# Kernel tuning notes

Hardware: AMD Instinct MI355X
Metric: run time of the kernel (lower is better)

Reference implementation:

```python
"""Hybrid bidirectional encoder trunk with parallel head groups (Hymba-style), run for two request batches.

Each layer:
  h = RMSNorm(x)
  p = h @ W_in  (one combined projection whose columns are partitioned among three mixers)
    mixer A (short gated conv, D/4 channels):   gB * conv3_centred(gC * xA)
    mixer B (differential attention, D/2 width): (softmax(q1 k1^T) - lambda softmax(q2 k2^T)) v, sub-RMSNorm, *(1-lambda_init)
    mixer C (chunked spatial-gating MLP, D/4):   u * (W_s RMSNorm(v) + b) within 128-token chunks, per head group
  x = x + concat(A, B, C) @ W_out
  x = x + relu(RMSNorm(x) @ W_up)^2 @ W_down
Inputs:  x_prompt (BATCH, SEQ, D_MODEL), x_sample (DEC_BATCH, DEC_SEQ, D_MODEL), per-layer weights stacked on a leading DEPTH axis.
Outputs: (y_prompt (BATCH, SEQ, D_MODEL), y_sample (DEC_BATCH, DEC_SEQ, D_MODEL)).
"""
import math
import jax, jax.numpy as jnp
from jax import lax

D_MODEL = 2048
BATCH = 2
SEQ = 4096
DEPTH = 2
DEC_BATCH = 2
DEC_SEQ = 16384

CONV_CH = D_MODEL // 4
CONV_WIDTH = 3
ATT_HD = 64
ATT_VD = 2 * ATT_HD
ATT_WIDTH = D_MODEL // 2
ATT_HEADS = ATT_WIDTH // ATT_VD
ATT_QK = ATT_HEADS * 2 * ATT_HD
ROT_DIM = ATT_HD // 4
ROPE_THETA = 500000.0
Q_BLOCK = 128
MLP_WIDTH = D_MODEL // 4
CHUNK = 128
MLP_HD = 128
MLP_HEADS = MLP_WIDTH // MLP_HD
D_FF = 4 * D_MODEL
EPS = 1e-6
SPLIT_SIZES = (CONV_CH, CONV_CH, CONV_CH, ATT_QK, ATT_QK, ATT_WIDTH, MLP_WIDTH, MLP_WIDTH)
IN_WIDTH = 3 * CONV_CH + 2 * ATT_QK + ATT_WIDTH + 2 * MLP_WIDTH
MIX_WIDTH = CONV_CH + ATT_WIDTH + MLP_WIDTH


def rms_norm(x, g):
    xf = x.astype(jnp.float32)
    y = xf * lax.rsqrt(jnp.mean(xf * xf, axis=-1, keepdims=True) + EPS)
    return (y * g.astype(jnp.float32)).astype(x.dtype)


def rope_tables(s):
    inv = ROPE_THETA ** (-jnp.arange(0, ROT_DIM, 2, dtype=jnp.float32) / ROT_DIM)
    ang = jnp.arange(s, dtype=jnp.float32)[:, None] * inv[None, :]
    return jnp.cos(ang), jnp.sin(ang)


def apply_partial_rope(x, cos, sin):
    half = ROT_DIM // 2
    xf = x.astype(jnp.float32)
    x1 = xf[..., :half]
    x2 = xf[..., half:ROT_DIM]
    c = cos[None, :, None, None, :]
    s = sin[None, :, None, None, :]
    out = jnp.concatenate([x1 * c - x2 * s, x2 * c + x1 * s, xf[..., ROT_DIM:]], axis=-1)
    return out.astype(x.dtype)


def short_conv_mixer(xa, gb, gc, w_conv):
    z = gc * xa
    zp = jnp.pad(z, ((0, 0), (1, 1), (0, 0)))
    conv = w_conv[0] * zp[:, :-2] + w_conv[1] * zp[:, 1:-1] + w_conv[2] * zp[:, 2:]
    return gb * conv


def diff_attention(q, k, v, lam, g_subln, lambda_init):
    b, s = q.shape[0], q.shape[1]
    nb = s // Q_BLOCK
    qb = q.reshape(b, nb, Q_BLOCK, ATT_HEADS, 2, ATT_HD).swapaxes(0, 1)
    scale = ATT_HD ** -0.5

    def block(qblk):
        sc = jnp.einsum('bqhcd,bkhcd->bhcqk', qblk, k).astype(jnp.float32) * scale
        p = jax.nn.softmax(sc, axis=-1)
        a = p[:, :, 0] - lam * p[:, :, 1]
        return jnp.einsum('bhqk,bkhe->bqhe', a.astype(v.dtype), v)

    o = lax.map(block, qb)
    o = o.swapaxes(0, 1).reshape(b, s, ATT_HEADS, ATT_VD)
    o = rms_norm(o, g_subln) * (1.0 - lambda_init)
    return o.reshape(b, s, ATT_WIDTH)


def chunk_spatial_gating(u, v, w_s, b_s, g_v):
    b, s, _ = u.shape
    n = s // CHUNK
    vn = rms_norm(v.reshape(b, n, CHUNK, MLP_HEADS, MLP_HD), g_v)
    mixed = jnp.einsum('hqp,bnphd->bnqhd', w_s, vn) + b_s.T[None, None, :, :, None]
    return u * mixed.reshape(b, s, MLP_WIDTH)


def encoder_layer(x, l, cos, sin, norm1_g, w_in, conv_w, q_norm_g, k_norm_g,
                  lam_q1, lam_k1, lam_q2, lam_k2, subln_g, sgu_norm_g, sgu_w, sgu_b,
                  w_out, norm2_g, w_up, w_down):
    b, s, _ = x.shape
    h = rms_norm(x, norm1_g[l])
    proj = h @ w_in[l]
    points = []
    acc = 0
    for sz in SPLIT_SIZES[:-1]:
        acc += sz
        points.append(acc)
    a_x, a_b, a_c, q, k, v, c_u, c_v = jnp.split(proj, points, axis=-1)

    out_a = short_conv_mixer(a_x, a_b, a_c, conv_w[l])

    q = q.reshape(b, s, ATT_HEADS, 2, ATT_HD)
    k = k.reshape(b, s, ATT_HEADS, 2, ATT_HD)
    v = v.reshape(b, s, ATT_HEADS, ATT_VD)
    q = apply_partial_rope(rms_norm(q, q_norm_g[l]), cos, sin)
    k = apply_partial_rope(rms_norm(k, k_norm_g[l]), cos, sin)
    lambda_init = 0.8 - 0.6 * math.exp(-0.3 * l)
    lam = (jnp.exp(jnp.sum(lam_q1[l].astype(jnp.float32) * lam_k1[l].astype(jnp.float32)))
           - jnp.exp(jnp.sum(lam_q2[l].astype(jnp.float32) * lam_k2[l].astype(jnp.float32)))
           + lambda_init)
    out_b = diff_attention(q, k, v, lam, subln_g[l], lambda_init)

    out_c = chunk_spatial_gating(jax.nn.gelu(c_u), jax.nn.gelu(c_v), sgu_w[l], sgu_b[l], sgu_norm_g[l])

    mixed = jnp.concatenate([out_a, out_b, out_c], axis=-1)
    x = x + mixed @ w_out[l]

    h2 = rms_norm(x, norm2_g[l])
    x = x + jnp.square(jax.nn.relu(h2 @ w_up[l])) @ w_down[l]
    return x


def run_trunk(x, norm1_g, w_in, conv_w, q_norm_g, k_norm_g, lam_q1, lam_k1, lam_q2, lam_k2,
              subln_g, sgu_norm_g, sgu_w, sgu_b, w_out, norm2_g, w_up, w_down):
    cos, sin = rope_tables(x.shape[1])
    for l in range(DEPTH):
        x = encoder_layer(x, l, cos, sin, norm1_g, w_in, conv_w, q_norm_g, k_norm_g,
                          lam_q1, lam_k1, lam_q2, lam_k2, subln_g, sgu_norm_g, sgu_w, sgu_b,
                          w_out, norm2_g, w_up, w_down)
    return x


def setup_inputs(seed: int = 0) -> dict:
    key = jax.random.key(seed)
    ks = jax.random.split(key, 20)
    f32 = jnp.float32

    def nrm(k, shape, scale):
        return jax.random.normal(k, shape, f32) * scale

    def gain(k, shape):
        return 1.0 + 0.02 * jax.random.normal(k, shape, f32)

    return {
        "x_prompt": nrm(ks[0], (BATCH, SEQ, D_MODEL), 1.0),
        "x_sample": nrm(ks[1], (DEC_BATCH, DEC_SEQ, D_MODEL), 1.0),
        "norm1_g": gain(ks[2], (DEPTH, D_MODEL)),
        "w_in": nrm(ks[3], (DEPTH, D_MODEL, IN_WIDTH), D_MODEL ** -0.5),
        "conv_w": nrm(ks[4], (DEPTH, CONV_WIDTH, CONV_CH), CONV_WIDTH ** -0.5),
        "q_norm_g": gain(ks[5], (DEPTH, ATT_HD)),
        "k_norm_g": gain(ks[6], (DEPTH, ATT_HD)),
        "lam_q1": nrm(ks[7], (DEPTH, ATT_HD), 0.1),
        "lam_k1": nrm(ks[8], (DEPTH, ATT_HD), 0.1),
        "lam_q2": nrm(ks[9], (DEPTH, ATT_HD), 0.1),
        "lam_k2": nrm(ks[10], (DEPTH, ATT_HD), 0.1),
        "subln_g": gain(ks[11], (DEPTH, ATT_VD)),
        "sgu_norm_g": gain(ks[12], (DEPTH, MLP_HD)),
        "sgu_w": nrm(ks[13], (DEPTH, MLP_HEADS, CHUNK, CHUNK), CHUNK ** -0.5),
        "sgu_b": 1.0 + nrm(ks[14], (DEPTH, MLP_HEADS, CHUNK), 0.01),
        "w_out": nrm(ks[15], (DEPTH, MIX_WIDTH, D_MODEL), MIX_WIDTH ** -0.5),
        "norm2_g": gain(ks[16], (DEPTH, D_MODEL)),
        "w_up": nrm(ks[17], (DEPTH, D_MODEL, D_FF), D_MODEL ** -0.5),
        "w_down": nrm(ks[18], (DEPTH, D_FF, D_MODEL), D_FF ** -0.5),
    }


def reference(x_prompt, x_sample, norm1_g, w_in, conv_w, q_norm_g, k_norm_g, lam_q1, lam_k1,
              lam_q2, lam_k2, subln_g, sgu_norm_g, sgu_w, sgu_b, w_out, norm2_g, w_up, w_down):
    y_prompt = run_trunk(x_prompt, norm1_g, w_in, conv_w, q_norm_g, k_norm_g, lam_q1, lam_k1,
                         lam_q2, lam_k2, subln_g, sgu_norm_g, sgu_w, sgu_b, w_out, norm2_g,
                         w_up, w_down)
    y_sample = run_trunk(x_sample, norm1_g, w_in, conv_w, q_norm_g, k_norm_g, lam_q1, lam_k1,
                         lam_q2, lam_k2, subln_g, sgu_norm_g, sgu_w, sgu_b, w_out, norm2_g,
                         w_up, w_down)
    return (y_prompt, y_sample)
```

## Files before the change

kernel.hip:

```cpp
#include <hip/hip_runtime.h>
#include <hip/hip_cooperative_groups.h>
#include <hip/hip_bf16.h>
#include <cstdio>
#include <cstdint>
namespace cg = cooperative_groups;
namespace pg8 {
#define PG8_LAS __attribute__((address_space(3)))
typedef unsigned short bf16_t;
typedef short bf16x8 __attribute__((ext_vector_type(8)));
typedef float f32x4 __attribute__((ext_vector_type(4)));
typedef unsigned u32x4 __attribute__((ext_vector_type(4)));
constexpr int BM = 256, BK = 64, HALF = 128, HTB = HALF * BK * 2  , STAGE_BYTES = 8 * HTB, NXCD = 8, WGM = 8;

__host__ __device__ __forceinline__ int lds_byte(int r, int c) { const int st = (r >> 4) * 2 + (c >> 5), rr = r & 15, cc = c & 31, ob = rr * 64 + cc * 2; return st * 1024 + (ob ^ (((ob >> 9) & 1) << 5)); }
__host__ __device__ __forceinline__ void stage_rc(int b, int& R, int& C) { const int st = b / 1024, sb = b % 1024, swz = sb ^ (((sb >> 9) & 1) << 5); R = (st >> 1) * 16 + swz / 64; C = (st & 1) * 32 + (swz % 64) / 2; }
__host__ __device__ __forceinline__ int perm32(int rho) { const int n = rho >> 4, i = rho & 15; return 8 * (i >> 2) + 4 * n + (i & 3); }

struct Unit { int pm, pn; };
struct Gemm { const bf16_t* A; const bf16_t* Bt; int M, N, K; };

struct StaticOrder {
    int nM, nN, nwg, G, c;
    __host__ __device__ void init(int M, int N, int G_, int c_) { nM = M / BM; nN = N / BM; nwg = nM * nN; G = G_; c = c_; }
    __host__ __device__ bool next(int i, Unit& u) const {
        const long L = (long)i * G + c; if (L >= nwg) return false;
        int wgid = (int)L; { const int q = nwg / NXCD, r = nwg % NXCD, xcd = wgid % NXCD, off = wgid / NXCD; wgid = (xcd < r ? xcd * (q + 1) : r * (q + 1) + (xcd - r) * q) + off; }
        const int nig = WGM * nN, gid = wgid / nig, fm = gid * WGM, gsz = (nM - fm) < WGM ? (nM - fm) : WGM;
        u.pm = fm + ((wgid % nig) % gsz); u.pn = (wgid % nig) / gsz; return true;
    }
    __device__ __forceinline__ void a_ready(const Unit&) const {}
    __device__ __forceinline__ void done(const Unit&) const {}
};

__device__ __forceinline__ unsigned cvt_pk_bf16(float lo, float hi) { unsigned r; asm volatile("v_cvt_pk_bf16_f32 %0, %1, %2" : "=v"(r) : "v"(lo), "v"(hi)); return r; }
typedef float f32x2 __attribute__((ext_vector_type(2)));
typedef unsigned u32x2 __attribute__((ext_vector_type(2)));
template <int ACT> struct EpiBf16 {
    static constexpr bool PERM = true, AFTER_DRAIN = false;
    bf16_t* O; int ldc;
    __device__ __forceinline__ void operator()(const f32x4 (&acc)[2][2][4][2], const Unit& u, int wr, int wc, int fr, int fq) const {
        const int row0 = u.pm * BM + wr * 64 + fr; const int col0 = u.pn * BM + wc * 32 + 8 * fq;
#pragma unroll
        for (int ai = 0; ai < 2; ++ai)
#pragma unroll
            for (int m = 0; m < 4; ++m) { bf16_t* rowp = O + (size_t)(row0 + ai * HALF + m * 16) * ldc + col0;
#pragma unroll
                for (int bj = 0; bj < 2; ++bj) { f32x4 v0 = acc[ai][bj][m][0], v1 = acc[ai][bj][m][1];
                    if (ACT == 2) {
#pragma unroll
                        for (int e = 0; e < 4; ++e) { float a = fmaxf(v0[e], 0.f), b = fmaxf(v1[e], 0.f); v0[e] = a * a; v1[e] = b * b; } }
                    u32x4 w; w.x = cvt_pk_bf16(v0[0], v0[1]); w.y = cvt_pk_bf16(v0[2], v0[3]); w.z = cvt_pk_bf16(v1[0], v1[1]); w.w = cvt_pk_bf16(v1[2], v1[3]);
                    *(u32x4*)(rowp + bj * HALF) = w; } }
    }
};
struct EpiResF32 {
    static constexpr bool PERM = false, AFTER_DRAIN = false;
    const float* res_lo; const float* res_hi; int split_pm; float* out; int ldc;
    __device__ __forceinline__ void operator()(const f32x4 (&acc)[2][2][4][2], const Unit& u, int wr, int wc, int fr, int fq) const {
        const float* rbase = (u.pm < split_pm) ? res_lo : (res_hi - (size_t)split_pm * BM * ldc);
        const int col0 = u.pn * BM + wc * 32 + 4 * fq;
#pragma unroll
        for (int ai = 0; ai < 2; ++ai)
#pragma unroll
            for (int m = 0; m < 4; ++m) { const size_t off = (size_t)(u.pm * BM + ai * HALF + wr * 64 + m * 16 + fr) * ldc + col0;
#pragma unroll
                for (int bj = 0; bj < 2; ++bj)
#pragma unroll
                    for (int n = 0; n < 2; ++n) { const f32x4 bs = *(const f32x4*)(rbase + off + bj * HALF + n * 16); *(f32x4*)(out + off + bj * HALF + n * 16) = bs + acc[ai][bj][m][n]; }
                asm volatile("" ::: "memory"); }
    }
};
template <class Epi, class Sched, bool ALIGN_EPI = false, bool SP2 = false>
__device__ __forceinline__ void gemm_phase(PG8_LAS unsigned char* lds, const Gemm g, const Sched& S, const Epi& E) {
    int tid = threadIdx.x; asm volatile("" : "+v"(tid));
    const int wid = __builtin_amdgcn_readfirstlane(tid >> 6), lane = tid & 63, wr = wid >> 2, wc = wid & 3, fr = lane & 15, fq = lane >> 4;
    const int K = g.K, nt = K / BK;
    unsigned voffA[2], voffB[2];
#pragma unroll
    for (int i = 0; i < 2; ++i) { int R, C; stage_rc(tid * 16 + i * 8192, R, C); const int Rb = Epi::PERM ? ((R & ~31) + perm32(R & 31)) : R;
        voffA[i] = (unsigned)(R * K + C) * 2u; voffB[i] = (unsigned)(Rb * K + C) * 2u; }
    const size_t kstep = (size_t)(BK * 2);
    const size_t hstep = (size_t)HALF * K * 2;
    const size_t tstep = 2 * hstep;
    const unsigned ldsw = (unsigned)wid * 1024u;
    const int aoff = lds_byte(wr * 64 + fr, fq * 8), boff = lds_byte(wc * 32 + fr, fq * 8);
#define PG8_SA(b, h) (((b) * 2 + (h)) * HTB)
#define PG8_SB(b, h) ((4 + (b) * 2 + (h)) * HTB)
#define PG8_STAGE(bufoff, gbase, voff) do { _Pragma("unroll") for (int _i = 0; _i < 2; ++_i) \
        __builtin_amdgcn_global_load_lds((const unsigned*)((const char*)(gbase) + (voff)[_i]), (PG8_LAS unsigned*)(lds + (bufoff) + ldsw + _i * 8192), 16, 0, 0); } while (0)
#define PG8_LDA(dst, b, h) do { _Pragma("unroll") for (int m = 0; m < 4; ++m) _Pragma("unroll") for (int k = 0; k < 2; ++k) dst[m][k] = *(const PG8_LAS bf16x8*)(lds + PG8_SA(b, h) + aoff + m * 2048 + k * 1024); } while (0)
#define PG8_LDB(dst, b, h) do { _Pragma("unroll") for (int n = 0; n < 2; ++n) _Pragma("unroll") for (int k = 0; k < 2; ++k) dst[n][k] = *(const PG8_LAS bf16x8*)(lds + PG8_SB(b, h) + boff + n * 2048 + k * 1024); } while (0)
#define PG8_MMA(ai, bj, At, Bt) do { __builtin_amdgcn_s_setprio(1); _Pragma("unroll") for (int m = 0; m < 4; ++m) _Pragma("unroll") for (int n = 0; n < 2; ++n) _Pragma("unroll") for (int k = 0; k < 2; ++k) \
        acc[ai][bj][m][n] = __builtin_amdgcn_mfma_f32_16x16x32_bf16(Bt[n][k], At[m][k], acc[ai][bj][m][n], 0, 0, 0); __builtin_amdgcn_s_setprio(0); } while (0)
#define PG8_WAIT_V(n) asm volatile("s_waitcnt vmcnt(" #n ")" ::: "memory")
#define PG8_WAIT_L(n) asm volatile("s_waitcnt lgkmcnt(" #n ")" ::: "memory")
#define PG8_BAR __builtin_amdgcn_s_barrier()
#define PG8_SCHED __builtin_amdgcn_sched_barrier(0)
    Unit cur, nxt; int ui = 0;
    if (!S.next(0, cur)) return;
    f32x4 acc[2][2][4][2];
#pragma unroll
    for (int a = 0; a < 2; ++a)
#pragma unroll
        for (int b = 0; b < 2; ++b)
#pragma unroll
            for (int m = 0; m < 4; ++m)
#pragma unroll
                for (int n = 0; n < 2; ++n) acc[a][b][m][n] = (f32x4){0.f, 0.f, 0.f, 0.f};
    bf16x8 At[4][2], B0[2][2], B1[2][2];
    const char* cA = (const char*)g.A + (size_t)cur.pm * tstep; const char* cB = (const char*)g.Bt + (size_t)cur.pn * tstep;
    S.a_ready(cur);
    if constexpr (SP2) {
        PG8_STAGE(PG8_SB(0, 0), cB, voffB); PG8_STAGE(PG8_SB(0, 1), cB + hstep, voffB); PG8_STAGE(PG8_SA(0, 0), cA, voffA); PG8_STAGE(PG8_SA(0, 1), cA + hstep, voffA);
        if (wr == 1) PG8_BAR;
        PG8_WAIT_V(2); PG8_BAR;
        PG8_STAGE(PG8_SB(1, 0), cB + kstep, voffB); PG8_STAGE(PG8_SA(1, 0), cA + kstep, voffA); PG8_STAGE(PG8_SB(1, 1), cB + hstep + kstep, voffB);
        PG8_WAIT_V(6); PG8_BAR;
    } else {
        PG8_STAGE(PG8_SB(0, 0), cB, voffB); PG8_STAGE(PG8_SA(0, 0), cA, voffA); PG8_STAGE(PG8_SB(0, 1), cB + hstep, voffB); PG8_STAGE(PG8_SA(0, 1), cA + hstep, voffA);
        if (wr == 1) PG8_BAR;
        PG8_WAIT_V(4); PG8_BAR;
        PG8_STAGE(PG8_SB(1, 0), cB + kstep, voffB); PG8_STAGE(PG8_SA(1, 0), cA + kstep, voffA); PG8_STAGE(PG8_SB(1, 1), cB + hstep + kstep, voffB);
        PG8_WAIT_V(6); PG8_BAR;
    }
    for (;;) {
        const bool has_next = S.next(ui + 1, nxt);
        const char* nA = has_next ? (const char*)g.A + (size_t)nxt.pm * tstep : cA; const char* nB = has_next ? (const char*)g.Bt + (size_t)nxt.pn * tstep : cB;
        for (int t = 0; t < nt; t += 2) {
            const bool last = (t == nt - 2);
            const char* a1 = cA + (size_t)(t + 1) * kstep;
            const char* a2 = last ? nA : cA + (size_t)(t + 2) * kstep; const char* b2 = last ? nB : cB + (size_t)(t + 2) * kstep;
            const char* a3 = a2 + kstep; const char* b3 = b2 + kstep;
            if (last && has_next) S.a_ready(nxt);
            if constexpr (SP2) {
            PG8_LDB(B0, 0, 0); PG8_LDB(B1, 0, 1); PG8_SCHED; PG8_LDA(At, 0, 0); PG8_STAGE(PG8_SA(1, 1), a1 + hstep, voffA);
            PG8_WAIT_V(8); PG8_WAIT_L(0); PG8_BAR; PG8_MMA(0, 0, At, B0); PG8_MMA(0, 1, At, B1); PG8_BAR; PG8_SCHED;
            PG8_LDA(At, 0, 1); PG8_STAGE(PG8_SB(0, 0), b2, voffB); PG8_STAGE(PG8_SB(0, 1), b2 + hstep, voffB); PG8_STAGE(PG8_SA(0, 0), a2, voffA);
            PG8_WAIT_V(8); PG8_WAIT_L(0); PG8_BAR; PG8_MMA(1, 0, At, B0); PG8_MMA(1, 1, At, B1); PG8_BAR; PG8_SCHED;
            PG8_LDB(B0, 1, 0); PG8_LDB(B1, 1, 1); PG8_SCHED; PG8_LDA(At, 1, 0); PG8_STAGE(PG8_SA(0, 1), a2 + hstep, voffA);
            PG8_WAIT_V(8); PG8_WAIT_L(0); PG8_BAR; PG8_MMA(0, 0, At, B0); PG8_MMA(0, 1, At, B1); PG8_BAR; PG8_SCHED;
            PG8_LDA(At, 1, 1); PG8_STAGE(PG8_SB(1, 0), b3, voffB); PG8_STAGE(PG8_SB(1, 1), b3 + hstep, voffB); PG8_STAGE(PG8_SA(1, 0), a3, voffA);
            PG8_WAIT_V(8); PG8_WAIT_L(0); PG8_BAR; PG8_MMA(1, 0, At, B0); PG8_MMA(1, 1, At, B1); PG8_BAR; PG8_SCHED;
            } else {
            PG8_LDB(B0, 0, 0); PG8_SCHED; PG8_LDA(At, 0, 0); PG8_STAGE(PG8_SA(1, 1), a1 + hstep, voffA);
            PG8_WAIT_L(8); PG8_BAR; PG8_WAIT_L(0); PG8_MMA(0, 0, At, B0); PG8_BAR; PG8_SCHED;
            PG8_LDB(B1, 0, 1); PG8_STAGE(PG8_SB(0, 0), b2, voffB);
            PG8_BAR; PG8_WAIT_L(0); PG8_MMA(0, 1, At, B1); PG8_BAR;
            PG8_LDA(At, 0, 1); PG8_STAGE(PG8_SA(0, 0), a2, voffA);
            PG8_BAR; PG8_WAIT_L(0); PG8_MMA(1, 0, At, B0); PG8_BAR; PG8_SCHED;
            PG8_STAGE(PG8_SB(0, 1), b2 + hstep, voffB);
            PG8_WAIT_V(6); PG8_BAR; PG8_MMA(1, 1, At, B1); PG8_BAR;
            PG8_LDB(B0, 1, 0); PG8_SCHED; PG8_LDA(At, 1, 0); PG8_STAGE(PG8_SA(0, 1), a2 + hstep, voffA);
            PG8_WAIT_L(8); PG8_BAR; PG8_WAIT_L(0); PG8_MMA(0, 0, At, B0); PG8_BAR; PG8_SCHED;
            PG8_LDB(B1, 1, 1); PG8_STAGE(PG8_SB(1, 0), b3, voffB);
            PG8_BAR; PG8_WAIT_L(0); PG8_MMA(0, 1, At, B1); PG8_BAR;
            PG8_LDA(At, 1, 1); PG8_STAGE(PG8_SA(1, 0), a3, voffA);
            PG8_BAR; PG8_WAIT_L(0); PG8_MMA(1, 0, At, B0); PG8_BAR; PG8_SCHED;
            PG8_STAGE(PG8_SB(1, 1), b3 + hstep, voffB);
            PG8_WAIT_V(6); PG8_BAR; PG8_MMA(1, 1, At, B1); PG8_BAR;
            }
        }
        if constexpr (ALIGN_EPI) { if (wr == 0) PG8_BAR; }
        if constexpr (!Epi::AFTER_DRAIN) { E(acc, cur, wr, wc, fr, fq); S.done(cur); }
        if (!has_next) break;
#pragma unroll
        for (int a = 0; a < 2; ++a)
#pragma unroll
            for (int b = 0; b < 2; ++b)
#pragma unroll
                for (int m = 0; m < 4; ++m)
#pragma unroll
                    for (int n = 0; n < 2; ++n) acc[a][b][m][n] = (f32x4){0.f, 0.f, 0.f, 0.f};
        cur = nxt; cA = nA; cB = nB; ++ui;
        if constexpr (ALIGN_EPI) { if (wr == 1) PG8_BAR; }
    }
    PG8_WAIT_V(0);
    if constexpr (!ALIGN_EPI) { if (wr == 0) PG8_BAR; }
    PG8_BAR;
    if constexpr (Epi::AFTER_DRAIN) { E.fused(acc, cur, wr, wc, fr, fq, lds, wid, lane); S.done(cur); }
#undef PG8_SA
#undef PG8_SB
#undef PG8_STAGE
#undef PG8_LDA
#undef PG8_LDB
#undef PG8_MMA
#undef PG8_WAIT_V
#undef PG8_WAIT_L
#undef PG8_BAR
#undef PG8_SCHED
}
}

#ifndef PROBE_REP_ATT
#define PROBE_REP_ATT 1
#endif
#ifndef PROBE_REP_UP
#define PROBE_REP_UP 1
#endif
#ifndef PROBE_XSYNC
#define PROBE_XSYNC 0
#endif
#ifndef PHM
#define PHM 127
#endif
#ifndef MK_SINGLE
#define MK_SINGLE 1
#endif
constexpr int DM = 2048, MP = 8192, M_ALL = 40960, SEQ_P = 4096, SEQ_S = 16384, INW = 5632, DFF = 8192, NLAYER = 2;
constexpr int OFF_AX = 0, OFF_AB = 512, OFF_AC = 1024, OFF_Q = 1536, OFF_K = 2560, OFF_V = 3584, OFF_CU = 4608, OFF_CV = 5120;
constexpr int MIX_A = 0, MIX_B = 512, MIX_C = 1536;
constexpr float EPS = 1e-6f;
constexpr float C2 = 0.18033688011112042f;
constexpr size_t MiB = 1u << 20;
constexpr size_t WS_WT = 1 * MiB, WT_LAYER = 94 * MiB, WT_IN = 0, WT_OUT = 22 * MiB, WT_UP = 30 * MiB, WT_DN = 62 * MiB;
constexpr size_t WS_XN = 190 * MiB, WS_H = 352 * MiB, WS_PROJ = 352 * MiB, WS_MIX = 792 * MiB, WS_END = 992 * MiB;
static_assert(WS_WT + 2 * WT_LAYER <= WS_XN && WS_XN + (size_t)M_ALL * DM * 2 <= WS_H && WS_PROJ + (size_t)M_ALL * INW * 2 <= WS_MIX && WS_MIX + (size_t)M_ALL * DM * 2 <= WS_END && WS_H + (size_t)M_ALL * DFF * 2 <= WS_END, "ws map");
constexpr int NWAVES = 8, LDS_BYTES = 147456;

typedef unsigned short bf16;
typedef unsigned v4u __attribute__((ext_vector_type(4)));
typedef unsigned v2u __attribute__((ext_vector_type(2)));
typedef float f32x4 __attribute__((ext_vector_type(4)));
#define DI __device__ __forceinline__

DI unsigned pk2(float lo, float hi) { return pg8::cvt_pk_bf16(lo, hi); }
DI float bflo(unsigned u) { return __uint_as_float(u << 16); }
DI float bfhi(unsigned u) { return __uint_as_float(u & 0xffff0000u); }
DI float wave_sum(float v) {
#pragma unroll
    for (int o = 1; o < 64; o <<= 1) v += __shfl_xor(v, o);
    return v;
}
DI float wave_max(float v) {
#pragma unroll
    for (int o = 1; o < 64; o <<= 1) v = fmaxf(v, __shfl_xor(v, o));
    return v;
}
DI float gelu_tanh(float x) {
    const float z = x * (0.7978845608028654f + 0.035677408136300125f * x * x);
    const float e = __builtin_amdgcn_exp2f(-2.8853900817779268f * z);
    return x * __builtin_amdgcn_rcpf(1.0f + e);
}

DI void transpose_item(const float* W, int K, int N, bf16* WT, float* scr, int item, int lane) {
    const int nblk = N / 32, kb = item / nblk, nb = item % nblk, k0 = 64 * kb, n0 = 32 * nb;
#pragma unroll 32
    for (int i = 0; i < 32; ++i) { const int kk = 2 * i + (lane >> 5); scr[kk * 33 + (lane & 31)] = W[(size_t)(k0 + kk) * N + n0 + (lane & 31)]; }
    asm volatile("s_waitcnt lgkmcnt(0)" ::: "memory");
    const int c = lane & 7;
#pragma unroll
    for (int j = 0; j < 4; ++j) { const int n = (lane >> 3) + 8 * j; const float* s = scr + (8 * c) * 33 + n;
        v4u o; o.x = pk2(s[0 * 33], s[1 * 33]); o.y = pk2(s[2 * 33], s[3 * 33]); o.z = pk2(s[4 * 33], s[5 * 33]); o.w = pk2(s[6 * 33], s[7 * 33]);
        *(v4u*)(WT + (size_t)(n0 + n) * K + k0 + 8 * c) = o; }
    asm volatile("s_waitcnt lgkmcnt(0)" ::: "memory");
}
DI void norm_row(const float* xrow, const float* g, bf16* orow, int lane) {
    const f32x4* xr = (const f32x4*)xrow + lane; const f32x4* gr = (const f32x4*)g + lane;
    f32x4 v[8]; float s = 0.f;
#pragma unroll
    for (int j = 0; j < 8; ++j) { v[j] = xr[64 * j]; s += (v[j].x * v[j].x + v[j].y * v[j].y) + (v[j].z * v[j].z + v[j].w * v[j].w); }
    const float rstd = 1.0f / sqrtf(wave_sum(s) * (1.f / DM) + EPS);
    v2u* o8 = (v2u*)orow + lane;
#pragma unroll
    for (int j = 0; j < 8; ++j) { const f32x4 gg = gr[64 * j]; v2u w; w.x = pk2(v[j].x * rstd * gg.x, v[j].y * rstd * gg.y); w.y = pk2(v[j].z * rstd * gg.z, v[j].w * rstd * gg.w); o8[64 * j] = w; }
}

__constant__ double ROPE_INV[8] = {1.0, 0.19392274474868576, 0.03760603093086393, 0.007292664737217109, 0.001414213562373095, 0.0002742481756762073, 5.318295896944988e-05, 1.031338537721246e-05};
DI void qk_row(bf16* P, int row, int pos, const float* qg, const float* kg, int lane) {
    bf16* p = P + (size_t)row * INW + OFF_Q + lane * 32;
    v4u raw[4];
#pragma unroll
    for (int i = 0; i < 4; ++i) raw[i] = *(const v4u*)(p + 8 * i);
    float x[32];
#pragma unroll
    for (int i = 0; i < 4; ++i) { x[8 * i + 0] = bflo(raw[i].x); x[8 * i + 1] = bfhi(raw[i].x); x[8 * i + 2] = bflo(raw[i].y); x[8 * i + 3] = bfhi(raw[i].y);
        x[8 * i + 4] = bflo(raw[i].z); x[8 * i + 5] = bfhi(raw[i].z); x[8 * i + 6] = bflo(raw[i].w); x[8 * i + 7] = bfhi(raw[i].w); }
    float ss = 0.f;
#pragma unroll
    for (int i = 0; i < 32; ++i) ss += x[i] * x[i];
    ss += __shfl_xor(ss, 1);
    const float rstd = 1.0f / sqrtf(ss * (1.f / 64.f) + EPS);
    const bool isq = lane < 32; const int half = lane & 1;
    const float* g = (isq ? qg : kg) + half * 32;
#pragma unroll
    for (int i = 0; i < 8; ++i) { const f32x4 gg = *(const f32x4*)(g + 4 * i); x[4 * i] *= rstd * gg.x; x[4 * i + 1] *= rstd * gg.y; x[4 * i + 2] *= rstd * gg.z; x[4 * i + 3] *= rstd * gg.w; }
    const double t = (double)pos * ROPE_INV[lane & 7] * 0.15915494309189535;
    const float fr = (float)(t - rint(t));
    const float cs = __builtin_amdgcn_cosf(fr), sn = __builtin_amdgcn_sinf(fr);
#pragma unroll
    for (int i = 0; i < 8; ++i) { const float c = __shfl(cs, i), s = __shfl(sn, i);
        if (half == 0) { const float a = x[i], b = x[i + 8]; x[i] = a * c - b * s; x[i + 8] = b * c + a * s; } }
    const float sc = isq ? C2 : 1.0f;
#pragma unroll
    for (int i = 0; i < 4; ++i) { v4u w; w.x = pk2(x[8 * i] * sc, x[8 * i + 1] * sc); w.y = pk2(x[8 * i + 2] * sc, x[8 * i + 3] * sc); w.z = pk2(x[8 * i + 4] * sc, x[8 * i + 5] * sc); w.w = pk2(x[8 * i + 6] * sc, x[8 * i + 7] * sc);
        *(v4u*)(p + 8 * i) = w; }
}
DI void unpack8(const v4u r, float* x) { x[0] = bflo(r.x); x[1] = bfhi(r.x); x[2] = bflo(r.y); x[3] = bfhi(r.y); x[4] = bflo(r.z); x[5] = bfhi(r.z); x[6] = bflo(r.w); x[7] = bfhi(r.w); }
DI void conv_row(const bf16* P, bf16* MIX, int row, int pos, int S, const float* cw, int lane) {
    const bf16* p = P + (size_t)row * INW + lane * 8;
    const v4u z4 = {0u, 0u, 0u, 0u};
    const v4u xa0 = *(const v4u*)(p + OFF_AX), gc0 = *(const v4u*)(p + OFF_AC), gb0 = *(const v4u*)(p + OFF_AB);
    const v4u xam = pos > 0 ? *(const v4u*)(p - INW + OFF_AX) : z4, gcm = pos > 0 ? *(const v4u*)(p - INW + OFF_AC) : z4;
    const v4u xap = pos < S - 1 ? *(const v4u*)(p + INW + OFF_AX) : z4, gcp = pos < S - 1 ? *(const v4u*)(p + INW + OFF_AC) : z4;
    float a0[8], c0[8], b0[8], am[8], cm[8], ap[8], cp[8];
    unpack8(xa0, a0); unpack8(gc0, c0); unpack8(gb0, b0); unpack8(xam, am); unpack8(gcm, cm); unpack8(xap, ap); unpack8(gcp, cp);
    float w0[8], w1[8], w2[8];
#pragma unroll
    for (int i = 0; i < 2; ++i) { const f32x4 a = *(const f32x4*)(cw + lane * 8 + 4 * i), b = *(const f32x4*)(cw + 512 + lane * 8 + 4 * i), c = *(const f32x4*)(cw + 1024 + lane * 8 + 4 * i);
        w0[4 * i] = a.x; w0[4 * i + 1] = a.y; w0[4 * i + 2] = a.z; w0[4 * i + 3] = a.w; w1[4 * i] = b.x; w1[4 * i + 1] = b.y; w1[4 * i + 2] = b.z; w1[4 * i + 3] = b.w;
        w2[4 * i] = c.x; w2[4 * i + 1] = c.y; w2[4 * i + 2] = c.z; w2[4 * i + 3] = c.w; }
    float o[8];
#pragma unroll
    for (int j = 0; j < 8; ++j) o[j] = b0[j] * (w0[j] * (cm[j] * am[j]) + w1[j] * (c0[j] * a0[j]) + w2[j] * (cp[j] * ap[j]));
    v4u w; w.x = pk2(o[0], o[1]); w.y = pk2(o[2], o[3]); w.z = pk2(o[4], o[5]); w.w = pk2(o[6], o[7]);
    *(v4u*)(MIX + (size_t)row * DM + MIX_A + lane * 8) = w;
}

namespace att {
using bf16x8 = __attribute__((ext_vector_type(8))) short;
using s16x4  = __attribute__((ext_vector_type(4))) short;
using f32x16 = __attribute__((ext_vector_type(16))) float;
using u32x4  = __attribute__((ext_vector_type(4))) unsigned;
constexpr int KVBLK = 64;
constexpr int SHM_V = 16384, SHM_K = 16384, SCR_OFF = 98304;
#define KSWZ(row, colB) ((row) * 256 + ((colB) ^ (((row) & 7) << 4)))
#define SBAR() __builtin_amdgcn_sched_barrier(0)
DI int crow(int r, int hi) { return (r & 3) + 8 * (r >> 2) + 4 * hi; }
DI unsigned cvtpk(float lo, float hi) { unsigned r; asm volatile("v_cvt_pk_bf16_f32 %0, %1, %2" : "=v"(r) : "v"(lo), "v"(hi)); return r; }
DI int v_st(int k, int c) { const int kk = (k & ~0xC) | ((k & 4) << 1) | ((k & 8) >> 1); return ((kk >> 3) * 4 + (c >> 5)) * 512 + ((kk & 7) * 32 + (c & 31)) * 2; }
DI int v_rd_base(int lane) { return ((lane & 3) << 3) | (((lane >> 2) & 3) << 6) | (((lane >> 4) & 1) << 5) | (((lane >> 5) & 1) << 8); }
constexpr int v_rd_off(int d0, int ks, int half) { return d0 * 512 + ks * 4096 + half * 2048; }
template <int OFF> DI s16x4 tr_read(int vb) { s16x4 r; asm volatile("ds_read_b64_tr_b16 %0, %1 offset:%2" : "=&v"(r) : "v"(vb), "i"(OFF) : "memory"); return r; }
template <int D0> DI void pv_one(f32x16& od, int vb, bf16x8 pa0, bf16x8 pa1, bf16x8 pa2, bf16x8 pa3) {
  const s16x4 l0 = tr_read<v_rd_off(D0, 0, 0)>(vb), h0 = tr_read<v_rd_off(D0, 0, 1)>(vb), l1 = tr_read<v_rd_off(D0, 1, 0)>(vb), h1 = tr_read<v_rd_off(D0, 1, 1)>(vb);
  const s16x4 l2 = tr_read<v_rd_off(D0, 2, 0)>(vb), h2 = tr_read<v_rd_off(D0, 2, 1)>(vb), l3 = tr_read<v_rd_off(D0, 3, 0)>(vb), h3 = tr_read<v_rd_off(D0, 3, 1)>(vb);
  asm volatile("s_waitcnt lgkmcnt(0)" ::: "memory"); SBAR();
#define PK(L, H) (bf16x8){L[0], L[1], L[2], L[3], H[0], H[1], H[2], H[3]}
  od = __builtin_amdgcn_mfma_f32_32x32x16_bf16(pa0, PK(l0, h0), od, 0, 0, 0);
  od = __builtin_amdgcn_mfma_f32_32x32x16_bf16(pa1, PK(l1, h1), od, 0, 0, 0);
  od = __builtin_amdgcn_mfma_f32_32x32x16_bf16(pa2, PK(l2, h2), od, 0, 0, 0);
  od = __builtin_amdgcn_mfma_f32_32x32x16_bf16(pa3, PK(l3, h3), od, 0, 0, 0);
#undef PK
}
DI void pv_d0(f32x16* o, int vb, bf16x8 pa0, bf16x8 pa1, bf16x8 pa2, bf16x8 pa3) {
  pv_one<0>(o[0], vb, pa0, pa1, pa2, pa3); pv_one<1>(o[1], vb, pa0, pa1, pa2, pa3); pv_one<2>(o[2], vb, pa0, pa1, pa2, pa3); pv_one<3>(o[3], vb, pa0, pa1, pa2, pa3);
}
template <bool SHIFT> DI void qkt(f32x16& p0, f32x16& p1, const char* Ks, const bf16x8* qr, int r32, int hi, int c, float negmb) {
  if constexpr (SHIFT) {
#pragma unroll
    for (int r = 0; r < 16; ++r) { p0[r] = negmb; p1[r] = negmb; }
  } else { p0 = f32x16{}; p1 = f32x16{}; }
#pragma unroll
  for (int d0 = 0; d0 < 4; ++d0) { const int cb = (c * 64 + d0 * 16 + hi * 8) * 2;
    const bf16x8 b0 = *reinterpret_cast<const bf16x8*>(Ks + KSWZ(r32, cb));
    const bf16x8 b1 = *reinterpret_cast<const bf16x8*>(Ks + KSWZ(32 + r32, cb));
    p0 = __builtin_amdgcn_mfma_f32_32x32x16_bf16(b0, qr[d0], p0, 0, 0, 0);
    p1 = __builtin_amdgcn_mfma_f32_32x32x16_bf16(b1, qr[d0], p1, 0, 0, 0); }
}
DI void expA(f32x16& p0) {
#pragma unroll
  for (int r = 0; r < 16; ++r) p0[r] = __builtin_amdgcn_exp2f(p0[r]);
}
DI void finishSM(f32x16& p0, f32x16& p1, float& l_reg, bf16x8& pa0, bf16x8& pa1, bf16x8& pa2, bf16x8& pa3) {
#pragma unroll
  for (int r = 0; r < 16; ++r) p1[r] = __builtin_amdgcn_exp2f(p1[r]);
  float ps = 0.f;
#pragma unroll
  for (int r = 0; r < 16; ++r) ps += p0[r];
#pragma unroll
  for (int r = 0; r < 16; ++r) ps += p1[r];
  l_reg += ps;
#define PK4(P, BASE, OUT) do { unsigned a0 = cvtpk(P[BASE + 0], P[BASE + 1]), a1 = cvtpk(P[BASE + 2], P[BASE + 3]);   \
    unsigned b0 = cvtpk(P[BASE + 4], P[BASE + 5]), b1 = cvtpk(P[BASE + 6], P[BASE + 7]);                              \
    auto r0 = __builtin_amdgcn_permlane32_swap(a0, b0, false, false); auto r1 = __builtin_amdgcn_permlane32_swap(a1, b1, false, false); \
    u32x4 w = {r0[0], r1[0], r0[1], r1[1]}; OUT = *reinterpret_cast<bf16x8*>(&w); } while (0)
  PK4(p0, 0, pa0); PK4(p0, 8, pa1); PK4(p1, 0, pa2); PK4(p1, 8, pa3);
#undef PK4
}
DI void glds16(const void* gsrc, unsigned lds_dst) { unsigned keep;
  asm volatile("s_mov_b32 %0, m0\n\ts_mov_b32 m0, %2\n\ts_nop 0\n\tglobal_load_lds_dwordx4 %1, off\n\ts_mov_b32 m0, %0" : "=&s"(keep) : "v"(gsrc), "s"(lds_dst) : "memory"); }
#define WAIT_BAR(N) asm volatile("s_waitcnt vmcnt(" #N ") lgkmcnt(0)\n\ts_barrier" ::: "memory")
template <bool SHIFT> DI void attn_unit(const bf16* __restrict__ Qb, const bf16* __restrict__ Kh, const bf16* __restrict__ Vh, bf16* __restrict__ Ob, int seq, char* lds,
                  float negmb, float lam, const float* __restrict__ gsub, float post) {
  int tid = threadIdx.x; asm volatile("" : "+v"(tid));
  const int lane = tid & 63, r32 = lane & 31, hi = lane >> 5; const int wid = __builtin_amdgcn_readfirstlane(tid >> 6), c = wid >> 2, wq = wid & 3;
  char* K_ring = lds; char* V_ring = lds + 3 * SHM_K;
  float* wsf = (float*)(lds + SCR_OFF) + wid * 64;
  const unsigned lds0 = (unsigned)(uintptr_t)lds;
  float l_reg = 0.f; f32x16 o[4] = {}; bf16x8 qr[4];
  const bf16* Qw = Qb + (size_t)(wq * 32 + r32) * INW + c * 64 + hi * 8;
#pragma unroll
  for (int d0 = 0; d0 < 4; ++d0) qr[d0] = *reinterpret_cast<const bf16x8*>(Qw + d0 * 16);
  const bf16* ksrc0; const bf16* ksrc1; const bf16* vsrc0; const bf16* vsrc1;
  { const int row0 = 8 * wid + (lane >> 4), row1 = row0 + 4, cp = lane & 15;
    ksrc0 = Kh + (size_t)row0 * INW + ((cp ^ (row0 & 7)) << 3); ksrc1 = Kh + (size_t)row1 * INW + ((cp ^ (row1 & 7)) << 3);
    const int kk = 8 * wid + ((lane & 31) >> 2), kkey = (kk & ~0xC) | ((kk & 4) << 1) | ((kk & 8) >> 1), cc = (lane >> 5) * 32 + (lane & 3) * 8;
    vsrc0 = Vh + (size_t)kkey * INW + cc; vsrc1 = vsrc0 + 64; }
  const unsigned kdst = lds0 + (unsigned)wid * 2048u, vdst = lds0 + 3u * SHM_K + (unsigned)wid * 2048u;
#define DMA_K(t, slot) do { const size_t to_ = (size_t)(t) * (KVBLK * INW); const unsigned d_ = (unsigned)__builtin_amdgcn_readfirstlane(kdst + (unsigned)(slot)); glds16(ksrc0 + to_, d_); glds16(ksrc1 + to_, d_ + 1024u); } while (0)
#define DMA_V(t, slot) do { const size_t to_ = (size_t)(t) * (KVBLK * INW); const unsigned d_ = (unsigned)__builtin_amdgcn_readfirstlane(vdst + (unsigned)(slot)); glds16(vsrc0 + to_, d_); glds16(vsrc1 + to_, d_ + 1024u); } while (0)
  const int vb0 = (int)(lds0 + 3u * SHM_K) + v_rd_base(lane);
  f32x16 pA0, pA1, pB0, pB1; bf16x8 pa0, pa1, pa2, pa3; const int NT = seq / KVBLK;
  int s0 = 0, s1 = SHM_K, s2 = 2 * SHM_K;
#define ROT() do { const int t_ = s0; s0 = s1; s1 = s2; s2 = t_; } while (0)
  DMA_K(0, 0); DMA_K(1, SHM_K); DMA_V(0, 0);
  WAIT_BAR(4);
  DMA_K(2, 2 * SHM_K); DMA_V(1, SHM_K);
  qkt<SHIFT>(pA0, pA1, K_ring, qr, r32, hi, c, negmb); expA(pA0);
#define ITER(CUR0, CUR1, PRV0, PRV1, j) do { \
    WAIT_BAR(4); \
    { const int tk_ = ((j) + 2 < NT) ? (j) + 2 : NT - 1, tv_ = ((j) + 1 < NT) ? (j) + 1 : NT - 1; DMA_K(tk_, s0); DMA_V(tv_, s2); } \
    SBAR(); qkt<SHIFT>(CUR0, CUR1, K_ring + s1, qr, r32, hi, c, negmb); \
    finishSM(PRV0, PRV1, l_reg, pa0, pa1, pa2, pa3); SBAR(); \
    pv_d0(o, vb0 + s0, pa0, pa1, pa2, pa3); expA(CUR0); \
    ROT(); } while (0)
  for (int j = 1; j + 1 < NT; j += 2) {
    ITER(pB0, pB1, pA0, pA1, j);
    ITER(pA0, pA1, pB0, pB1, j + 1);
  }
  ITER(pB0, pB1, pA0, pA1, NT - 1);
  WAIT_BAR(0);
  finishSM(pB0, pB1, l_reg, pa0, pa1, pa2, pa3); SBAR();
  pv_d0(o, vb0 + s0, pa0, pa1, pa2, pa3);
#undef ITER
#undef ROT
#undef DMA_K
#undef DMA_V
  int lane_e = lane; asm volatile("" : "+v"(lane_e));
  {
  const int lane = lane_e, r32 = lane & 31, hi = lane >> 5;
  { auto rr = __builtin_amdgcn_permlane32_swap(__float_as_uint(l_reg), __float_as_uint(l_reg), false, false); l_reg = __uint_as_float(rr[0]) + __uint_as_float(rr[1]); }
  if (hi == 0) wsf[r32] = l_reg;
  asm volatile("s_waitcnt lgkmcnt(0)" ::: "memory");
  __syncthreads();
  float* X = (float*)lds + wq * 4096;
  if (c == 1) {
#pragma unroll
    for (int r = 0; r < 16; ++r) { const float rl = __builtin_amdgcn_rcpf(wsf[crow(r, hi)]);
#pragma unroll
      for (int d0 = 0; d0 < 4; ++d0) X[(d0 * 16 + r) * 64 + lane] = o[d0][r] * rl; }
  }
  __syncthreads();
  if (c == 0) {
    float g4[4];
#pragma unroll
    for (int d0 = 0; d0 < 4; ++d0) g4[d0] = gsub[32 * d0 + r32] * post;
#pragma unroll
    for (int r = 0; r < 16; ++r) { const float rl = __builtin_amdgcn_rcpf(wsf[crow(r, hi)]); float dv[4]; float s = 0.f;
#pragma unroll
      for (int d0 = 0; d0 < 4; ++d0) { dv[d0] = o[d0][r] * rl - lam * X[(d0 * 16 + r) * 64 + lane]; s += dv[d0] * dv[d0]; }
#pragma unroll
      for (int off = 1; off < 32; off <<= 1) s += __shfl_xor(s, off);
      const float rs = 1.0f / sqrtf(s * (1.f / 128.f) + EPS); bf16* orow = Ob + (size_t)(wq * 32 + crow(r, hi)) * DM + r32;
#pragma unroll
      for (int d0 = 0; d0 < 4; ++d0) orow[32 * d0] = (bf16)(pk2(dv[d0] * rs * g4[d0], 0.f) & 0xffffu); }
  }
  }
  __syncthreads();
}
#undef SBAR
}

DI void sgu_unit(const bf16* P, bf16* MIX, int chunk, int hd, const float* Ws, const float* bs, const float* gv, char* lds) {
    using att::bf16x8; using att::f32x16;
    int tid = threadIdx.x; asm volatile("" : "+v"(tid));
    const int wid = tid >> 6, lane = tid & 63, r32 = lane & 31, hi = lane >> 5;
    bf16* vnT = (bf16*)lds;
    { const int p = tid >> 2, qtr = tid & 3; const bf16* src = P + (size_t)(chunk * 128 + p) * INW + OFF_CV + hd * 128 + qtr * 32;
      v4u raw[4];
#pragma unroll
      for (int i = 0; i < 4; ++i) raw[i] = *(const v4u*)(src + 8 * i);
      float x[32];
#pragma unroll
      for (int i = 0; i < 4; ++i) unpack8(raw[i], x + 8 * i);
      float ss = 0.f;
#pragma unroll
      for (int i = 0; i < 32; ++i) { x[i] = gelu_tanh(x[i]); ss += x[i] * x[i]; }
      ss += __shfl_xor(ss, 1); ss += __shfl_xor(ss, 2);
      const float rstd = 1.0f / sqrtf(ss * (1.f / 128.f) + EPS);
#pragma unroll
      for (int i = 0; i < 32; ++i) { const float v = x[i] * rstd * gv[qtr * 32 + i]; vnT[(qtr * 32 + i) * 136 + p] = (bf16)(pk2(v, 0.f) & 0xffffu); }
    }
    __syncthreads();
    const int qb = wid >> 1;
    bf16x8 a[8];
#pragma unroll
    for (int ks = 0; ks < 8; ++ks) { const float* w = Ws + (size_t)(32 * qb + r32) * 128 + 16 * ks + 8 * hi; const f32x4 w0 = *(const f32x4*)w, w1 = *(const f32x4*)(w + 4);
        att::u32x4 u = {pk2(w0.x, w0.y), pk2(w0.z, w0.w), pk2(w1.x, w1.y), pk2(w1.z, w1.w)}; a[ks] = *reinterpret_cast<bf16x8*>(&u); }
#pragma unroll
    for (int dd = 0; dd < 2; ++dd) { const int db = 2 * (wid & 1) + dd;
        f32x16 acc = {};
#pragma unroll
        for (int ks = 0; ks < 8; ++ks) { const bf16x8 b = *reinterpret_cast<const bf16x8*>(vnT + (32 * db + r32) * 136 + 16 * ks + 8 * hi);
            acc = __builtin_amdgcn_mfma_f32_32x32x16_bf16(a[ks], b, acc, 0, 0, 0); }
        const int d = 32 * db + r32;
#pragma unroll
        for (int i = 0; i < 16; ++i) { const int q = 32 * qb + att::crow(i, hi); const size_t tok = (size_t)chunk * 128 + q;
            const float uval = gelu_tanh(__uint_as_float((unsigned)P[tok * INW + OFF_CU + hd * 128 + d] << 16));
            MIX[tok * DM + MIX_C + hd * 128 + d] = (bf16)(pk2(uval * (acc[i] + bs[q]), 0.f) & 0xffffu); }
    }
    __syncthreads();
}

struct Args { const float* in[19]; float* out; unsigned char* ws; int ph_lo, ph_hi; };
constexpr int N_PHASES = 1 + 8 * NLAYER - 1;

__global__ void __launch_bounds__(NWAVES * 64, 2) mk_fwd(Args args) {
    extern __shared__ __attribute__((aligned(16))) unsigned char lds[];
    cg::grid_group grid = cg::this_grid();
    const int G = gridDim.x; const int bx = blockIdx.x; const int vcu = (G % 8 == 0) ? (bx % 8) * (G / 8) + bx / 8 : bx;
    const int NGW = G * NWAVES;
    unsigned char* ws = args.ws;
    const float* xp = args.in[0]; const float* xs = args.in[1];
    float* out = args.out;
    bf16* XN = (bf16*)(ws + WS_XN); bf16* PROJ = (bf16*)(ws + WS_PROJ); bf16* MIX = (bf16*)(ws + WS_MIX); bf16* HB = (bf16*)(ws + WS_H);

    for (int ph = args.ph_lo; ph < args.ph_hi; ++ph) {
        int tid = threadIdx.x; asm volatile("" : "+v"(tid));
        const int lane = tid & 63, wave = __builtin_amdgcn_readfirstlane(tid >> 6), gw = vcu * NWAVES + wave;
        const int l = (ph - 1) >> 3, k = (ph == 0) ? -1 : ((ph - 1) & 7);
        const unsigned char* wl = ws + WS_WT + (size_t)(l < 0 ? 0 : l) * WT_LAYER;
        if (ph == 0) {
#if PHM & 1
            float* scr = (float*)(lds + wave * 16384);
            constexpr int I_IN = 32 * 176, I_OUT = 32 * 64, I_UP = 32 * 256, I_DN = 128 * 64, I_L = I_IN + I_OUT + I_UP + I_DN;
            for (int it = gw; it < NLAYER * I_L; it += NGW) {
                const int ll = it / I_L; int r = it % I_L; unsigned char* wb = ws + WS_WT + (size_t)ll * WT_LAYER;
                if (r < I_IN) { transpose_item(args.in[3] + (size_t)ll * DM * INW, DM, INW, (bf16*)(wb + WT_IN), scr, r, lane); continue; } r -= I_IN;
                if (r < I_OUT) { transpose_item(args.in[15] + (size_t)ll * DM * DM, DM, DM, (bf16*)(wb + WT_OUT), scr, r, lane); continue; } r -= I_OUT;
                if (r < I_UP) { transpose_item(args.in[17] + (size_t)ll * DM * DFF, DM, DFF, (bf16*)(wb + WT_UP), scr, r, lane); continue; } r -= I_UP;
                transpose_item(args.in[18] + (size_t)ll * DFF * DM, DFF, DM, (bf16*)(wb + WT_DN), scr, r, lane);
            }
            for (int m = gw; m < M_ALL; m += NGW) norm_row(m < MP ? xp + (size_t)m * DM : xs + (size_t)(m - MP) * DM, args.in[2], XN + (size_t)m * DM, lane);
#endif
        } else if (k == 0) {
#if PHM & 2
            pg8::Gemm g{XN, (const bf16*)(wl + WT_IN), M_ALL, INW, DM}; pg8::StaticOrder S; S.init(M_ALL, INW, G, bx);
            pg8::EpiBf16<0> E{PROJ, INW};
            pg8::gemm_phase<pg8::EpiBf16<0>, pg8::StaticOrder, true, true>((PG8_LAS unsigned char*)lds, g, S, E);
#endif
        } else if (k == 1) {
#if PHM & 4
            const float* qg = args.in[5] + l * 64; const float* kg = args.in[6] + l * 64; const float* cw = args.in[4] + l * 1536;
            for (int m = gw; m < M_ALL; m += NGW) {
                const int pos = m < MP ? (m & (SEQ_P - 1)) : ((m - MP) & (SEQ_S - 1)); const int S = m < MP ? SEQ_P : SEQ_S;
                qk_row(PROJ, m, pos, qg, kg, lane);
                conv_row(PROJ, MIX, m, pos, S, cw, lane);
            }
            for (int u = vcu; u < (M_ALL / 128) * 4; u += G) { const int chunk = u >> 2, hd = u & 3;
                sgu_unit(PROJ, MIX, chunk, hd, args.in[13] + ((size_t)l * 4 + hd) * 128 * 128, args.in[14] + (l * 4 + hd) * 128, args.in[12] + l * 128, (char*)lds); }
#endif
        } else if (k == 2) {
#if PHM & 8
            const float linit = (l == 0) ? 0.2f : 0.35550906759096934f;
            const float s1 = wave_sum(args.in[7][l * 64 + lane] * args.in[8][l * 64 + lane]), s2 = wave_sum(args.in[9][l * 64 + lane] * args.in[10][l * 64 + lane]);
            const float lam = __uint_as_float(__builtin_amdgcn_readfirstlane(__float_as_uint(expf(s1) - expf(s2) + linit)));
            const float gq = wave_max(fabsf(args.in[5][l * 64 + lane])), gk = wave_max(fabsf(args.in[6][l * 64 + lane]));
            const float negmb = __uint_as_float(__builtin_amdgcn_readfirstlane(__float_as_uint(-(C2 * 64.0f * gq * gk))));
            for (int rep = 0; rep < PROBE_REP_ATT; ++rep)
            for (int t = vcu; t < 2560; t += G) {
                int pair, qb, seq, seqrow0;
                if (t < 2048) { const int i = t >> 8, v = t & 255; const int idx = (v >> 5) * 256 + i * 32 + (v & 31); pair = idx >> 7; qb = idx & 127; seq = SEQ_S; seqrow0 = MP + (pair >> 3) * SEQ_S; }
                else { const int t2 = t - 2048, i = t2 >> 8, v = t2 & 255; pair = 2 * (v >> 5) + i; qb = v & 31; seq = SEQ_P; seqrow0 = (pair >> 3) * SEQ_P; }
                const int h = pair & 7; const size_t row0 = (size_t)seqrow0 + (size_t)qb * 128;
                if (negmb >= -64.0f)
                att::attn_unit<false>(PROJ + row0 * INW + OFF_Q + h * 128, PROJ + (size_t)seqrow0 * INW + OFF_K + h * 128, PROJ + (size_t)seqrow0 * INW + OFF_V + h * 128,
                               MIX + row0 * DM + MIX_B + h * 128, seq, (char*)lds, 0.f, lam, args.in[11] + l * 128, 1.0f - linit);
                else
                att::attn_unit<true>(PROJ + row0 * INW + OFF_Q + h * 128, PROJ + (size_t)seqrow0 * INW + OFF_K + h * 128, PROJ + (size_t)seqrow0 * INW + OFF_V + h * 128,
                               MIX + row0 * DM + MIX_B + h * 128, seq, (char*)lds, negmb, lam, args.in[11] + l * 128, 1.0f - linit);
            }
#endif
        } else if (k == 3 || k == 6) {
#if PHM & 16
            pg8::Gemm g; if (k == 3) g = pg8::Gemm{MIX, (const bf16*)(wl + WT_OUT), M_ALL, DM, DM}; else g = pg8::Gemm{HB, (const bf16*)(wl + WT_DN), M_ALL, DM, DFF};
            pg8::StaticOrder S; S.init(M_ALL, DM, G, bx);
            pg8::EpiResF32 E; if (k == 3 && l == 0) E = pg8::EpiResF32{xp, xs, MP / 256, out, DM}; else E = pg8::EpiResF32{out, out, 0, out, DM};
            pg8::gemm_phase<pg8::EpiResF32, pg8::StaticOrder, true, true>((PG8_LAS unsigned char*)lds, g, S, E);
#endif
        } else if (k == 4 || k == 7) {
#if PHM & 32
            const float* gn = (k == 4) ? args.in[16] + l * DM : args.in[2] + (l + 1) * DM;
            for (int m = gw; m < M_ALL; m += NGW) norm_row(out + (size_t)m * DM, gn, XN + (size_t)m * DM, lane);
#endif
        } else {
#if PHM & 64
            pg8::Gemm g{XN, (const bf16*)(wl + WT_UP), M_ALL, DFF, DM}; pg8::StaticOrder S; S.init(M_ALL, DFF, G, bx);
            pg8::EpiBf16<2> E{HB, DFF};
            for (int rep = 0; rep < PROBE_REP_UP; ++rep)
            pg8::gemm_phase<pg8::EpiBf16<2>, pg8::StaticOrder, true, true>((PG8_LAS unsigned char*)lds, g, S, E);
#endif
        }
        if (ph + 1 < args.ph_hi) { grid.sync(); for (int e = 0; e < PROBE_XSYNC; ++e) grid.sync(); }
    }
}

extern "C" void kernel_launch(void* const* d_in, const int* in_sizes, int n_in, void* d_out, int out_size, void* d_ws, size_t ws_size, hipStream_t stream) {
    static int grid = 0;
    if (grid == 0) {
        if (n_in != 19 || out_size != M_ALL * DM || ws_size < WS_END) { fprintf(stderr, "kernel_launch: unexpected shapes: n_in %d out %d ws %zu (need %zu)\n", n_in, out_size, ws_size, (size_t)WS_END); grid = -1; return; }
        int dev = 0, cus = 0, per_cu = 0;
        if (hipGetDevice(&dev) != hipSuccess || hipDeviceGetAttribute(&cus, hipDeviceAttributeMultiprocessorCount, dev) != hipSuccess) { fprintf(stderr, "kernel_launch: device query failed\n"); grid = -1; return; }
        if (hipFuncSetAttribute((const void*)mk_fwd, hipFuncAttributeMaxDynamicSharedMemorySize, LDS_BYTES) != hipSuccess) { fprintf(stderr, "kernel_launch: hipFuncSetAttribute failed\n"); grid = -1; return; }
        if (hipOccupancyMaxActiveBlocksPerMultiprocessor(&per_cu, (const void*)mk_fwd, NWAVES * 64, LDS_BYTES) != hipSuccess || per_cu < 1) { fprintf(stderr, "kernel_launch: occupancy query gave %d\n", per_cu); per_cu = 1; }
        (void)hipGetLastError();
        grid = cus * 1;
        fprintf(stderr, "kernel_launch: grid %d (cus %d, per_cu %d)\n", grid, cus, per_cu);
    }
    if (grid < 0) return;
    Args a{};
    for (int i = 0; i < 19; ++i) a.in[i] = (const float*)d_in[i];
    a.out = (float*)d_out; a.ws = (unsigned char*)d_ws;
#if MK_SINGLE
    a.ph_lo = 0; a.ph_hi = N_PHASES;
    { void* kargs[] = {&a}; hipError_t e = hipLaunchCooperativeKernel((const void*)mk_fwd, dim3(grid), dim3(NWAVES * 64), kargs, LDS_BYTES, stream);
      if (e != hipSuccess) fprintf(stderr, "kernel_launch: cooperative launch failed: %s\n", hipGetErrorString(e)); }
#else
    for (int ph = 0; ph < N_PHASES; ++ph) { a.ph_lo = ph; a.ph_hi = ph + 1; void* kargs[] = {&a};
        hipError_t e = hipLaunchCooperativeKernel((const void*)mk_fwd, dim3(grid), dim3(NWAVES * 64), kargs, LDS_BYTES, stream);
        if (e != hipSuccess) { fprintf(stderr, "kernel_launch: cooperative launch %d failed: %s\n", ph, hipGetErrorString(e)); break; } }
#endif
}
```

Before: 15.01 ms.

## Add hierarchical XCD barrier, pad FFN hidden stride, fuse softmax finish into PV

Replaces grid.sync between phases (after the first) with a two-level per-XCD atomic barrier that counts arrivals per XCD, then one leader per XCD meets at a top-level counter. The barrier counters live at the start of the workspace, which is zeroed with a memset each launch. Also pads the FFN hidden activation and transposed down-projection weight to a row stride of DFF+128 to avoid cache and channel aliasing, and adds separate lda/ldb to the GEMM. Attention gets a new finish_pv that interleaves exp, bf16 packing via permlane32 swap, and PV MFMAs with V reads, dropping an LDS barrier. It also relaxes a compiler memory fence in the residual epilogue and adds probe repeat macros. The custom barrier risks hangs or relies on a timeout if arrival counts are wrong.

Result: no change. 14.72 ms (-1.9%).

```diff
diff --git a/kernel.hip b/kernel.hip
--- a/kernel.hip
+++ b/kernel.hip
@@ -17,7 +17,7 @@
 __host__ __device__ __forceinline__ int perm32(int rho) { const int n = rho >> 4, i = rho & 15; return 8 * (i >> 2) + 4 * n + (i & 3); }
 
 struct Unit { int pm, pn; };
-struct Gemm { const bf16_t* A; const bf16_t* Bt; int M, N, K; };
+struct Gemm { const bf16_t* A; const bf16_t* Bt; int M, N, K, lda, ldb; };
 
 struct StaticOrder {
     int nM, nN, nwg, G, c;
@@ -67,7 +67,7 @@
                 for (int bj = 0; bj < 2; ++bj)
 #pragma unroll
                     for (int n = 0; n < 2; ++n) { const f32x4 bs = *(const f32x4*)(rbase + off + bj * HALF + n * 16); *(f32x4*)(out + off + bj * HALF + n * 16) = bs + acc[ai][bj][m][n]; }
-                asm volatile("" ::: "memory"); }
+                if (m == 3) asm volatile("" ::: "memory"); }
     }
 };
 template <class Epi, class Sched, bool ALIGN_EPI = false, bool SP2 = false>
@@ -78,10 +78,10 @@
     unsigned voffA[2], voffB[2];
 #pragma unroll
     for (int i = 0; i < 2; ++i) { int R, C; stage_rc(tid * 16 + i * 8192, R, C); const int Rb = Epi::PERM ? ((R & ~31) + perm32(R & 31)) : R;
-        voffA[i] = (unsigned)(R * K + C) * 2u; voffB[i] = (unsigned)(Rb * K + C) * 2u; }
+        voffA[i] = (unsigned)(R * g.lda + C) * 2u; voffB[i] = (unsigned)(Rb * g.ldb + C) * 2u; }
     const size_t kstep = (size_t)(BK * 2);
-    const size_t hstep = (size_t)HALF * K * 2;
-    const size_t tstep = 2 * hstep;
+    const size_t hstepA = (size_t)HALF * g.lda * 2, hstepB = (size_t)HALF * g.ldb * 2;
+    const size_t tstepA = 2 * hstepA, tstepB = 2 * hstepB;
     const unsigned ldsw = (unsigned)wid * 1024u;
     const int aoff = lds_byte(wr * 64 + fr, fq * 8), boff = lds_byte(wc * 32 + fr, fq * 8);
 #define PG8_SA(b, h) (((b) * 2 + (h)) * HTB)
@@ -108,24 +108,24 @@
 #pragma unroll
                 for (int n = 0; n < 2; ++n) acc[a][b][m][n] = (f32x4){0.f, 0.f, 0.f, 0.f};
     bf16x8 At[4][2], B0[2][2], B1[2][2];
-    const char* cA = (const char*)g.A + (size_t)cur.pm * tstep; const char* cB = (const char*)g.Bt + (size_t)cur.pn * tstep;
+    const char* cA = (const char*)g.A + (size_t)cur.pm * tstepA; const char* cB = (const char*)g.Bt + (size_t)cur.pn * tstepB;
     S.a_ready(cur);
     if constexpr (SP2) {
-        PG8_STAGE(PG8_SB(0, 0), cB, voffB); PG8_STAGE(PG8_SB(0, 1), cB + hstep, voffB); PG8_STAGE(PG8_SA(0, 0), cA, voffA); PG8_STAGE(PG8_SA(0, 1), cA + hstep, voffA);
+        PG8_STAGE(PG8_SB(0, 0), cB, voffB); PG8_STAGE(PG8_SB(0, 1), cB + hstepB, voffB); PG8_STAGE(PG8_SA(0, 0), cA, voffA); PG8_STAGE(PG8_SA(0, 1), cA + hstepA, voffA);
         if (wr == 1) PG8_BAR;
         PG8_WAIT_V(2); PG8_BAR;
-        PG8_STAGE(PG8_SB(1, 0), cB + kstep, voffB); PG8_STAGE(PG8_SA(1, 0), cA + kstep, voffA); PG8_STAGE(PG8_SB(1, 1), cB + hstep + kstep, voffB);
+        PG8_STAGE(PG8_SB(1, 0), cB + kstep, voffB); PG8_STAGE(PG8_SA(1, 0), cA + kstep, voffA); PG8_STAGE(PG8_SB(1, 1), cB + hstepB + kstep, voffB);
         PG8_WAIT_V(6); PG8_BAR;
     } else {
-        PG8_STAGE(PG8_SB(0, 0), cB, voffB); PG8_STAGE(PG8_SA(0, 0), cA, voffA); PG8_STAGE(PG8_SB(0, 1), cB + hstep, voffB); PG8_STAGE(PG8_SA(0, 1), cA + hstep, voffA);
+        PG8_STAGE(PG8_SB(0, 0), cB, voffB); PG8_STAGE(PG8_SA(0, 0), cA, voffA); PG8_STAGE(PG8_SB(0, 1), cB + hstepB, voffB); PG8_STAGE(PG8_SA(0, 1), cA + hstepA, voffA);
         if (wr == 1) PG8_BAR;
         PG8_WAIT_V(4); PG8_BAR;
-        PG8_STAGE(PG8_SB(1, 0), cB + kstep, voffB); PG8_STAGE(PG8_SA(1, 0), cA + kstep, voffA); PG8_STAGE(PG8_SB(1, 1), cB + hstep + kstep, voffB);
+        PG8_STAGE(PG8_SB(1, 0), cB + kstep, voffB); PG8_STAGE(PG8_SA(1, 0), cA + kstep, voffA); PG8_STAGE(PG8_SB(1, 1), cB + hstepB + kstep, voffB);
         PG8_WAIT_V(6); PG8_BAR;
     }
     for (;;) {
         const bool has_next = S.next(ui + 1, nxt);
-        const char* nA = has_next ? (const char*)g.A + (size_t)nxt.pm * tstep : cA; const char* nB = has_next ? (const char*)g.Bt + (size_t)nxt.pn * tstep : cB;
+        const char* nA = has_next ? (const char*)g.A + (size_t)nxt.pm * tstepA : cA; const char* nB = has_next ? (const char*)g.Bt + (size_t)nxt.pn * tstepB : cB;
         for (int t = 0; t < nt; t += 2) {
             const bool last = (t == nt - 2);
             const char* a1 = cA + (size_t)(t + 1) * kstep;
@@ -133,30 +133,30 @@
             const char* a3 = a2 + kstep; const char* b3 = b2 + kstep;
             if (last && has_next) S.a_ready(nxt);
             if constexpr (SP2) {
-            PG8_LDB(B0, 0, 0); PG8_LDB(B1, 0, 1); PG8_SCHED; PG8_LDA(At, 0, 0); PG8_STAGE(PG8_SA(1, 1), a1 + hstep, voffA);
+            PG8_LDB(B0, 0, 0); PG8_LDB(B1, 0, 1); PG8_SCHED; PG8_LDA(At, 0, 0); PG8_STAGE(PG8_SA(1, 1), a1 + hstepA, voffA);
             PG8_WAIT_V(8); PG8_WAIT_L(0); PG8_BAR; PG8_MMA(0, 0, At, B0); PG8_MMA(0, 1, At, B1); PG8_BAR; PG8_SCHED;
-            PG8_LDA(At, 0, 1); PG8_STAGE(PG8_SB(0, 0), b2, voffB); PG8_STAGE(PG8_SB(0, 1), b2 + hstep, voffB); PG8_STAGE(PG8_SA(0, 0), a2, voffA);
+            PG8_LDA(At, 0, 1); PG8_STAGE(PG8_SB(0, 0), b2, voffB); PG8_STAGE(PG8_SB(0, 1), b2 + hstepB, voffB); PG8_STAGE(PG8_SA(0, 0), a2, voffA);
             PG8_WAIT_V(8); PG8_WAIT_L(0); PG8_BAR; PG8_MMA(1, 0, At, B0); PG8_MMA(1, 1, At, B1); PG8_BAR; PG8_SCHED;
-            PG8_LDB(B0, 1, 0); PG8_LDB(B1, 1, 1); PG8_SCHED; PG8_LDA(At, 1, 0); PG8_STAGE(PG8_SA(0, 1), a2 + hstep, voffA);
+            PG8_LDB(B0, 1, 0); PG8_LDB(B1, 1, 1); PG8_SCHED; PG8_LDA(At, 1, 0); PG8_STAGE(PG8_SA(0, 1), a2 + hstepA, voffA);
             PG8_WAIT_V(8); PG8_WAIT_L(0); PG8_BAR; PG8_MMA(0, 0, At, B0); PG8_MMA(0, 1, At, B1); PG8_BAR; PG8_SCHED;
-            PG8_LDA(At, 1, 1); PG8_STAGE(PG8_SB(1, 0), b3, voffB); PG8_STAGE(PG8_SB(1, 1), b3 + hstep, voffB); PG8_STAGE(PG8_SA(1, 0), a3, voffA);
+            PG8_LDA(At, 1, 1); PG8_STAGE(PG8_SB(1, 0), b3, voffB); PG8_STAGE(PG8_SB(1, 1), b3 + hstepB, voffB); PG8_STAGE(PG8_SA(1, 0), a3, voffA);
             PG8_WAIT_V(8); PG8_WAIT_L(0); PG8_BAR; PG8_MMA(1, 0, At, B0); PG8_MMA(1, 1, At, B1); PG8_BAR; PG8_SCHED;
             } else {
-            PG8_LDB(B0, 0, 0); PG8_SCHED; PG8_LDA(At, 0, 0); PG8_STAGE(PG8_SA(1, 1), a1 + hstep, voffA);
+            PG8_LDB(B0, 0, 0); PG8_SCHED; PG8_LDA(At, 0, 0); PG8_STAGE(PG8_SA(1, 1), a1 + hstepA, voffA);
             PG8_WAIT_L(8); PG8_BAR; PG8_WAIT_L(0); PG8_MMA(0, 0, At, B0); PG8_BAR; PG8_SCHED;
             PG8_LDB(B1, 0, 1); PG8_STAGE(PG8_SB(0, 0), b2, voffB);
             PG8_BAR; PG8_WAIT_L(0); PG8_MMA(0, 1, At, B1); PG8_BAR;
             PG8_LDA(At, 0, 1); PG8_STAGE(PG8_SA(0, 0), a2, voffA);
             PG8_BAR; PG8_WAIT_L(0); PG8_MMA(1, 0, At, B0); PG8_BAR; PG8_SCHED;
-            PG8_STAGE(PG8_SB(0, 1), b2 + hstep, voffB);
+            PG8_STAGE(PG8_SB(0, 1), b2 + hstepB, voffB);
             PG8_WAIT_V(6); PG8_BAR; PG8_MMA(1, 1, At, B1); PG8_BAR;
-            PG8_LDB(B0, 1, 0); PG8_SCHED; PG8_LDA(At, 1, 0); PG8_STAGE(PG8_SA(0, 1), a2 + hstep, voffA);
+            PG8_LDB(B0, 1, 0); PG8_SCHED; PG8_LDA(At, 1, 0); PG8_STAGE(PG8_SA(0, 1), a2 + hstepA, voffA);
             PG8_WAIT_L(8); PG8_BAR; PG8_WAIT_L(0); PG8_MMA(0, 0, At, B0); PG8_BAR; PG8_SCHED;
             PG8_LDB(B1, 1, 1); PG8_STAGE(PG8_SB(1, 0), b3, voffB);
             PG8_BAR; PG8_WAIT_L(0); PG8_MMA(0, 1, At, B1); PG8_BAR;
             PG8_LDA(At, 1, 1); PG8_STAGE(PG8_SA(1, 0), a3, voffA);
             PG8_BAR; PG8_WAIT_L(0); PG8_MMA(1, 0, At, B0); PG8_BAR; PG8_SCHED;
-            PG8_STAGE(PG8_SB(1, 1), b3 + hstep, voffB);
+            PG8_STAGE(PG8_SB(1, 1), b3 + hstepB, voffB);
             PG8_WAIT_V(6); PG8_BAR; PG8_MMA(1, 1, At, B1); PG8_BAR;
             }
         }
@@ -200,6 +200,12 @@
 #ifndef PROBE_XSYNC
 #define PROBE_XSYNC 0
 #endif
+#ifndef PROBE_REP_MISC
+#define PROBE_REP_MISC 1
+#endif
+#ifndef PROBE_REP_WIN
+#define PROBE_REP_WIN 1
+#endif
 #ifndef PHM
 #define PHM 127
 #endif
@@ -212,9 +218,10 @@
 constexpr float EPS = 1e-6f;
 constexpr float C2 = 0.18033688011112042f;
 constexpr size_t MiB = 1u << 20;
-constexpr size_t WS_WT = 1 * MiB, WT_LAYER = 94 * MiB, WT_IN = 0, WT_OUT = 22 * MiB, WT_UP = 30 * MiB, WT_DN = 62 * MiB;
-constexpr size_t WS_XN = 190 * MiB, WS_H = 352 * MiB, WS_PROJ = 352 * MiB, WS_MIX = 792 * MiB, WS_END = 992 * MiB;
-static_assert(WS_WT + 2 * WT_LAYER <= WS_XN && WS_XN + (size_t)M_ALL * DM * 2 <= WS_H && WS_PROJ + (size_t)M_ALL * INW * 2 <= WS_MIX && WS_MIX + (size_t)M_ALL * DM * 2 <= WS_END && WS_H + (size_t)M_ALL * DFF * 2 <= WS_END, "ws map");
+constexpr int LDH = DFF + 128;
+constexpr size_t WS_WT = 1 * MiB, WT_LAYER = 96 * MiB, WT_IN = 0, WT_OUT = 22 * MiB, WT_UP = 30 * MiB, WT_DN = 62 * MiB;
+constexpr size_t WS_XN = 194 * MiB, WS_H = 356 * MiB, WS_PROJ = 356 * MiB, WS_MIX = 796 * MiB, WS_END = 1008 * MiB;
+static_assert(WT_DN + (size_t)DM * LDH * 2 <= WT_LAYER && WS_WT + 2 * WT_LAYER <= WS_XN && WS_XN + (size_t)M_ALL * DM * 2 <= WS_H && WS_PROJ + (size_t)M_ALL * INW * 2 <= WS_MIX && WS_MIX + (size_t)M_ALL * DM * 2 <= WS_END && WS_H + (size_t)M_ALL * LDH * 2 <= WS_END, "ws map");
 constexpr int NWAVES = 8, LDS_BYTES = 147456;
 
 typedef unsigned short bf16;
@@ -242,7 +249,7 @@
     return x * __builtin_amdgcn_rcpf(1.0f + e);
 }
 
-DI void transpose_item(const float* W, int K, int N, bf16* WT, float* scr, int item, int lane) {
+DI void transpose_item(const float* W, int K, int N, bf16* WT, int ldt, float* scr, int item, int lane) {
     const int nblk = N / 32, kb = item / nblk, nb = item % nblk, k0 = 64 * kb, n0 = 32 * nb;
 #pragma unroll 32
     for (int i = 0; i < 32; ++i) { const int kk = 2 * i + (lane >> 5); scr[kk * 33 + (lane & 31)] = W[(size_t)(k0 + kk) * N + n0 + (lane & 31)]; }
@@ -251,7 +258,7 @@
 #pragma unroll
     for (int j = 0; j < 4; ++j) { const int n = (lane >> 3) + 8 * j; const float* s = scr + (8 * c) * 33 + n;
         v4u o; o.x = pk2(s[0 * 33], s[1 * 33]); o.y = pk2(s[2 * 33], s[3 * 33]); o.z = pk2(s[4 * 33], s[5 * 33]); o.w = pk2(s[6 * 33], s[7 * 33]);
-        *(v4u*)(WT + (size_t)(n0 + n) * K + k0 + 8 * c) = o; }
+        *(v4u*)(WT + (size_t)(n0 + n) * ldt + k0 + 8 * c) = o; }
     asm volatile("s_waitcnt lgkmcnt(0)" ::: "memory");
 }
 DI void norm_row(const float* xrow, const float* g, bf16* orow, int lane) {
@@ -377,6 +384,35 @@
   PK4(p0, 0, pa0); PK4(p0, 8, pa1); PK4(p1, 0, pa2); PK4(p1, 8, pa3);
 #undef PK4
 }
+DI unsigned cvtpk2(float lo, float hi) { typedef float f2_t __attribute__((ext_vector_type(2))); typedef __bf16 b2_t __attribute__((ext_vector_type(2))); f2_t v = {lo, hi}; b2_t b = __builtin_convertvector(v, b2_t); return __builtin_bit_cast(unsigned, b); }
+template <int I> DI void vrd(s16x4& l, s16x4& h, int vb) { constexpr int ks = I >> 2, d0 = I & 3; l = tr_read<v_rd_off(d0, ks, 0)>(vb); h = tr_read<v_rd_off(d0, ks, 1)>(vb); }
+#define TIEWAIT(N, L, H) asm volatile("s_waitcnt lgkmcnt(" #N ")" : "+v"(L), "+v"(H))
+#define PK4B(P, BASE, OUT) do { unsigned a0 = cvtpk2(P[BASE + 0], P[BASE + 1]), a1 = cvtpk2(P[BASE + 2], P[BASE + 3]);   \
+    unsigned b0 = cvtpk2(P[BASE + 4], P[BASE + 5]), b1 = cvtpk2(P[BASE + 6], P[BASE + 7]);                              \
+    auto r0 = __builtin_amdgcn_permlane32_swap(a0, b0, false, false); auto r1 = __builtin_amdgcn_permlane32_swap(a1, b1, false, false); \
+    u32x4 w = {r0[0], r1[0], r0[1], r1[1]}; OUT = *reinterpret_cast<bf16x8*>(&w); } while (0)
+#define PKV(L, H) (bf16x8){L[0], L[1], L[2], L[3], H[0], H[1], H[2], H[3]}
+#define PVSTEP(i, N, PA, SL, SH, NL, NH) do { TIEWAIT(N, SL, SH); o[(i) & 3] = __builtin_amdgcn_mfma_f32_32x32x16_bf16(PA, PKV(SL, SH), o[(i) & 3], 0, 0, 0); \
+    if constexpr ((i) + 3 < 16) vrd<((i) + 3 < 16 ? (i) + 3 : 15)>(NL, NH, vb); } while (0)
+DI void finish_pv(f32x16& p0, f32x16& p1, float& l_reg, f32x16* o, int vb) {
+  s16x4 l0, h0, l1, h1, l2, h2, l3, h3;
+  vrd<0>(l0, h0, vb); vrd<1>(l1, h1, vb); vrd<2>(l2, h2, vb);
+  bf16x8 pa0, pa1, pa2, pa3;
+  PK4B(p0, 0, pa0); PK4B(p0, 8, pa1);
+  PVSTEP(0, 4, pa0, l0, h0, l3, h3); PVSTEP(1, 4, pa0, l1, h1, l0, h0); PVSTEP(2, 4, pa0, l2, h2, l1, h1); PVSTEP(3, 4, pa0, l3, h3, l2, h2);
+  PVSTEP(4, 4, pa1, l0, h0, l3, h3); PVSTEP(5, 4, pa1, l1, h1, l0, h0); PVSTEP(6, 4, pa1, l2, h2, l1, h1); PVSTEP(7, 4, pa1, l3, h3, l2, h2);
+#pragma unroll
+  for (int r = 0; r < 16; ++r) p1[r] = __builtin_amdgcn_exp2f(p1[r]);
+  PK4B(p1, 0, pa2); PK4B(p1, 8, pa3);
+  PVSTEP(8, 4, pa2, l0, h0, l3, h3); PVSTEP(9, 4, pa2, l1, h1, l0, h0); PVSTEP(10, 4, pa2, l2, h2, l1, h1); PVSTEP(11, 4, pa2, l3, h3, l2, h2);
+  PVSTEP(12, 4, pa3, l0, h0, l3, h3); PVSTEP(13, 4, pa3, l1, h1, l0, h0); PVSTEP(14, 2, pa3, l2, h2, l1, h1); PVSTEP(15, 0, pa3, l3, h3, l2, h2);
+  float ps = 0.f;
+#pragma unroll
+  for (int r = 0; r < 16; ++r) ps += p0[r];
+#pragma unroll
+  for (int r = 0; r < 16; ++r) ps += p1[r];
+  l_reg += ps;
+}
 DI void glds16(const void* gsrc, unsigned lds_dst) { unsigned keep;
   asm volatile("s_mov_b32 %0, m0\n\ts_mov_b32 m0, %2\n\ts_nop 0\n\tglobal_load_lds_dwordx4 %1, off\n\ts_mov_b32 m0, %0" : "=&s"(keep) : "v"(gsrc), "s"(lds_dst) : "memory"); }
 #define WAIT_BAR(N) asm volatile("s_waitcnt vmcnt(" #N ") lgkmcnt(0)\n\ts_barrier" ::: "memory")
@@ -400,7 +436,7 @@
 #define DMA_K(t, slot) do { const size_t to_ = (size_t)(t) * (KVBLK * INW); const unsigned d_ = (unsigned)__builtin_amdgcn_readfirstlane(kdst + (unsigned)(slot)); glds16(ksrc0 + to_, d_); glds16(ksrc1 + to_, d_ + 1024u); } while (0)
 #define DMA_V(t, slot) do { const size_t to_ = (size_t)(t) * (KVBLK * INW); const unsigned d_ = (unsigned)__builtin_amdgcn_readfirstlane(vdst + (unsigned)(slot)); glds16(vsrc0 + to_, d_); glds16(vsrc1 + to_, d_ + 1024u); } while (0)
   const int vb0 = (int)(lds0 + 3u * SHM_K) + v_rd_base(lane);
-  f32x16 pA0, pA1, pB0, pB1; bf16x8 pa0, pa1, pa2, pa3; const int NT = seq / KVBLK;
+  f32x16 pA0, pA1, pB0, pB1; const int NT = seq / KVBLK;
   int s0 = 0, s1 = SHM_K, s2 = 2 * SHM_K;
 #define ROT() do { const int t_ = s0; s0 = s1; s1 = s2; s2 = t_; } while (0)
   DMA_K(0, 0); DMA_K(1, SHM_K); DMA_V(0, 0);
@@ -411,8 +447,7 @@
     WAIT_BAR(4); \
     { const int tk_ = ((j) + 2 < NT) ? (j) + 2 : NT - 1, tv_ = ((j) + 1 < NT) ? (j) + 1 : NT - 1; DMA_K(tk_, s0); DMA_V(tv_, s2); } \
     SBAR(); qkt<SHIFT>(CUR0, CUR1, K_ring + s1, qr, r32, hi, c, negmb); \
-    finishSM(PRV0, PRV1, l_reg, pa0, pa1, pa2, pa3); SBAR(); \
-    pv_d0(o, vb0 + s0, pa0, pa1, pa2, pa3); expA(CUR0); \
+    finish_pv(PRV0, PRV1, l_reg, o, vb0 + s0); expA(CUR0); \
     ROT(); } while (0)
   for (int j = 1; j + 1 < NT; j += 2) {
     ITER(pB0, pB1, pA0, pA1, j);
@@ -420,8 +455,7 @@
   }
   ITER(pB0, pB1, pA0, pA1, NT - 1);
   WAIT_BAR(0);
-  finishSM(pB0, pB1, l_reg, pa0, pa1, pa2, pa3); SBAR();
-  pv_d0(o, vb0 + s0, pa0, pa1, pa2, pa3);
+  finish_pv(pB0, pB1, l_reg, o, vb0 + s0);
 #undef ITER
 #undef ROT
 #undef DMA_K
@@ -502,6 +536,75 @@
     __syncthreads();
 }
 
+#define LAS __attribute__((address_space(3)))
+#define XB_TMO      128
+#define XB_XCNT(j)  (256  + 64 * (j))
+#define XB_XSUB(j)  (1280 + 64 * (j))
+#define XB_XGEN(j)  (2304 + 64 * (j))
+#define XB_TOP      3328
+#define XB_TOPGEN   3392
+#define XCD_BAR_WORDS 3456
+#define XB_SPIN_CAP (1u << 18)
+
+__device__ __forceinline__ unsigned xb_ld(unsigned* p)              { return __hip_atomic_load(p, __ATOMIC_RELAXED, __HIP_MEMORY_SCOPE_AGENT); }
+__device__ __forceinline__ unsigned xb_add(unsigned* p, unsigned v) { return __hip_atomic_fetch_add(p, v, __ATOMIC_RELAXED, __HIP_MEMORY_SCOPE_AGENT); }
+__device__ __forceinline__ unsigned xb_xcc_id() { return (unsigned)__builtin_amdgcn_s_getreg((3 << 11) | 20) & 0xFu; }
+#define XB_SPIN(cond, bar) do { unsigned _sp = 0; while (cond) { __builtin_amdgcn_s_sleep(1); \
+    if ((++_sp & 255u) == 0u) { if (xb_ld(&(bar)[XB_TMO])) break; if (_sp > XB_SPIN_CAP) { atomicAdd(&(bar)[XB_TMO], 1u); break; } } } } while (0)
+
+struct XcdBarrier {
+    unsigned* bar; unsigned x;
+    volatile LAS unsigned* st;
+};
+
+__device__ __forceinline__ XcdBarrier xcd_barrier_post(unsigned* bar, volatile LAS unsigned* st) {
+    XcdBarrier b; b.bar = bar; b.x = xb_xcc_id(); b.st = st;
+    if (threadIdx.x == 0) (void)xb_add(&bar[XB_XCNT(b.x)], 1u);
+    return b;
+}
+__device__ __forceinline__ void xcd_barrier_complete(unsigned* bar, unsigned x, unsigned& nloc, unsigned& nx) {
+    const unsigned G = gridDim.x * gridDim.y * gridDim.z;
+    unsigned sum, cnt, mine, sp = 0u;
+    for (;;) {
+        sum = 0u; cnt = 0u; mine = 0u;
+#pragma unroll
+        for (unsigned j = 0; j < 16; ++j) { const unsigned c = xb_ld(&bar[XB_XCNT(j)]); sum += c; cnt += (c > 0u) ? 1u : 0u; mine = (j == x) ? c : mine; }
+        if (sum == G) break;
+        __builtin_amdgcn_s_sleep(1);
+        if ((++sp & 255u) == 0u) { if (xb_ld(&bar[XB_TMO])) break; if (sp > XB_SPIN_CAP) { atomicAdd(&bar[XB_TMO], 1u); break; } }
+    }
+    nloc = mine > 0u ? mine : 1u; nx = cnt > 0u ? cnt : 1u;
+}
+
+__device__ __forceinline__ void xcd_barrier(const XcdBarrier& b) {
+    asm volatile("s_waitcnt vmcnt(0)" ::: "memory");
+    __syncthreads();
+    if (threadIdx.x == 0) {
+        unsigned* bar = b.bar;
+        __builtin_amdgcn_s_waitcnt(0);
+        unsigned nloc = b.st[0], nx = b.st[1];
+        if (nloc == 0u) { xcd_barrier_complete(bar, b.x, nloc, nx); b.st[0] = nloc; b.st[1] = nx; }
+        const unsigned old = xb_add(&bar[XB_XSUB(b.x)], 1u);
+        const unsigned gen = old / nloc;
+        if (old + 1u == (gen + 1u) * nloc) {
+            __builtin_amdgcn_fence(__ATOMIC_RELEASE, "agent");
+            asm volatile("s_waitcnt vmcnt(0)" ::: "memory");
+            const unsigned og = xb_add(&bar[XB_TOP], 1u);
+            const unsigned tg = og / nx;
+            if (og + 1u == (tg + 1u) * nx) xb_add(&bar[XB_TOPGEN], 1u);
+            else XB_SPIN(xb_ld(&bar[XB_TOPGEN]) == tg, bar);
+            __builtin_amdgcn_fence(__ATOMIC_ACQUIRE, "agent");
+            xb_add(&bar[XB_XGEN(b.x)], 1u);
+            asm volatile("s_waitcnt vmcnt(0)" ::: "memory");
+        } else {
+            XB_SPIN(xb_ld(&bar[XB_XGEN(b.x)]) == gen, bar);
+            __builtin_amdgcn_fence(__ATOMIC_ACQUIRE, "agent");
+            asm volatile("s_waitcnt vmcnt(0)" ::: "memory");
+        }
+    }
+    __syncthreads();
+}
+
 struct Args { const float* in[19]; float* out; unsigned char* ws; int ph_lo, ph_hi; };
 constexpr int N_PHASES = 1 + 8 * NLAYER - 1;
 
@@ -515,6 +618,10 @@
     float* out = args.out;
     bf16* XN = (bf16*)(ws + WS_XN); bf16* PROJ = (bf16*)(ws + WS_PROJ); bf16* MIX = (bf16*)(ws + WS_MIX); bf16* HB = (bf16*)(ws + WS_H);
 
+    volatile LAS unsigned* MISC = (volatile LAS unsigned*)((LAS unsigned char*)lds + 131072 + 320);
+    if (threadIdx.x < 32) MISC[threadIdx.x] = 0u;
+    __syncthreads();
+    const XcdBarrier bar = xcd_barrier_post((unsigned*)ws, MISC + 8);
     for (int ph = args.ph_lo; ph < args.ph_hi; ++ph) {
         int tid = threadIdx.x; asm volatile("" : "+v"(tid));
         const int lane = tid & 63, wave = __builtin_amdgcn_readfirstlane(tid >> 6), gw = vcu * NWAVES + wave;
@@ -522,21 +629,24 @@
         const unsigned char* wl = ws + WS_WT + (size_t)(l < 0 ? 0 : l) * WT_LAYER;
         if (ph == 0) {
 #if PHM & 1
+            for (int rep = 0; rep < PROBE_REP_MISC; ++rep) {
             float* scr = (float*)(lds + wave * 16384);
             constexpr int I_IN = 32 * 176, I_OUT = 32 * 64, I_UP = 32 * 256, I_DN = 128 * 64, I_L = I_IN + I_OUT + I_UP + I_DN;
             for (int it = gw; it < NLAYER * I_L; it += NGW) {
                 const int ll = it / I_L; int r = it % I_L; unsigned char* wb = ws + WS_WT + (size_t)ll * WT_LAYER;
-                if (r < I_IN) { transpose_item(args.in[3] + (size_t)ll * DM * INW, DM, INW, (bf16*)(wb + WT_IN), scr, r, lane); continue; } r -= I_IN;
-                if (r < I_OUT) { transpose_item(args.in[15] + (size_t)ll * DM * DM, DM, DM, (bf16*)(wb + WT_OUT), scr, r, lane); continue; } r -= I_OUT;
-                if (r < I_UP) { transpose_item(args.in[17] + (size_t)ll * DM * DFF, DM, DFF, (bf16*)(wb + WT_UP), scr, r, lane); continue; } r -= I_UP;
-                transpose_item(args.in[18] + (size_t)ll * DFF * DM, DFF, DM, (bf16*)(wb + WT_DN), scr, r, lane);
+                if (r < I_IN) { transpose_item(args.in[3] + (size_t)ll * DM * INW, DM, INW, (bf16*)(wb + WT_IN), DM, scr, r, lane); continue; } r -= I_IN;
+                if (r < I_OUT) { transpose_item(args.in[15] + (size_t)ll * DM * DM, DM, DM, (bf16*)(wb + WT_OUT), DM, scr, r, lane); continue; } r -= I_OUT;
+                if (r < I_UP) { transpose_item(args.in[17] + (size_t)ll * DM * DFF, DM, DFF, (bf16*)(wb + WT_UP), DM, scr, r, lane); continue; } r -= I_UP;
+                transpose_item(args.in[18] + (size_t)ll * DFF * DM, DFF, DM, (bf16*)(wb + WT_DN), LDH, scr, r, lane);
             }
             for (int m = gw; m < M_ALL; m += NGW) norm_row(m < MP ? xp + (size_t)m * DM : xs + (size_t)(m - MP) * DM, args.in[2], XN + (size_t)m * DM, lane);
+            }
 #endif
         } else if (k == 0) {
 #if PHM & 2
-            pg8::Gemm g{XN, (const bf16*)(wl + WT_IN), M_ALL, INW, DM}; pg8::StaticOrder S; S.init(M_ALL, INW, G, bx);
+            pg8::Gemm g{XN, (const bf16*)(wl + WT_IN), M_ALL, INW, DM, DM, DM}; pg8::StaticOrder S; S.init(M_ALL, INW, G, bx);
             pg8::EpiBf16<0> E{PROJ, INW};
+            for (int rep = 0; rep < PROBE_REP_WIN; ++rep)
             pg8::gemm_phase<pg8::EpiBf16<0>, pg8::StaticOrder, true, true>((PG8_LAS unsigned char*)lds, g, S, E);
 #endif
         } else if (k == 1) {
@@ -573,7 +683,7 @@
 #endif
         } else if (k == 3 || k == 6) {
 #if PHM & 16
-            pg8::Gemm g; if (k == 3) g = pg8::Gemm{MIX, (const bf16*)(wl + WT_OUT), M_ALL, DM, DM}; else g = pg8::Gemm{HB, (const bf16*)(wl + WT_DN), M_ALL, DM, DFF};
+            pg8::Gemm g; if (k == 3) g = pg8::Gemm{MIX, (const bf16*)(wl + WT_OUT), M_ALL, DM, DM, DM, DM}; else g = pg8::Gemm{HB, (const bf16*)(wl + WT_DN), M_ALL, DM, DFF, LDH, LDH};
             pg8::StaticOrder S; S.init(M_ALL, DM, G, bx);
             pg8::EpiResF32 E; if (k == 3 && l == 0) E = pg8::EpiResF32{xp, xs, MP / 256, out, DM}; else E = pg8::EpiResF32{out, out, 0, out, DM};
             pg8::gemm_phase<pg8::EpiResF32, pg8::StaticOrder, true, true>((PG8_LAS unsigned char*)lds, g, S, E);
@@ -581,17 +691,18 @@
         } else if (k == 4 || k == 7) {
 #if PHM & 32
             const float* gn = (k == 4) ? args.in[16] + l * DM : args.in[2] + (l + 1) * DM;
+            for (int rep = 0; rep < PROBE_REP_MISC; ++rep)
             for (int m = gw; m < M_ALL; m += NGW) norm_row(out + (size_t)m * DM, gn, XN + (size_t)m * DM, lane);
 #endif
         } else {
 #if PHM & 64
-            pg8::Gemm g{XN, (const bf16*)(wl + WT_UP), M_ALL, DFF, DM}; pg8::StaticOrder S; S.init(M_ALL, DFF, G, bx);
-            pg8::EpiBf16<2> E{HB, DFF};
+            pg8::Gemm g{XN, (const bf16*)(wl + WT_UP), M_ALL, DFF, DM, DM, DM}; pg8::StaticOrder S; S.init(M_ALL, DFF, G, bx);
+            pg8::EpiBf16<2> E{HB, LDH};
             for (int rep = 0; rep < PROBE_REP_UP; ++rep)
             pg8::gemm_phase<pg8::EpiBf16<2>, pg8::StaticOrder, true, true>((PG8_LAS unsigned char*)lds, g, S, E);
 #endif
         }
-        if (ph + 1 < args.ph_hi) { grid.sync(); for (int e = 0; e < PROBE_XSYNC; ++e) grid.sync(); }
+        if (ph + 1 < args.ph_hi) { if (ph == args.ph_lo) grid.sync(); else xcd_barrier(bar); }
     }
 }
 
@@ -608,6 +719,7 @@
         fprintf(stderr, "kernel_launch: grid %d (cus %d, per_cu %d)\n", grid, cus, per_cu);
     }
     if (grid < 0) return;
+    if (hipMemsetAsync(d_ws, 0, 65536, stream) != hipSuccess) { fprintf(stderr, "kernel_launch: memset failed\n"); return; }
     Args a{};
     for (int i = 0; i < 19; ++i) a.in[i] = (const float*)d_in[i];
     a.out = (float*)d_out; a.ws = (unsigned char*)d_ws;
```
